# Performance work log

Hardware: AMD Instinct MI355X
Metric: run time of the kernel (lower is better)

## Reference

```python
"""Hybrid bidirectional encoder trunk (DEPTH layers) applied to two request batches with the same weights.

Inputs:
  x_prompt (BATCH, SEQ, D_MODEL), x_sample (DEC_BATCH, DEC_SEQ, D_MODEL)
  c_prompt (BATCH, D_MODEL), c_sample (DEC_BATCH, D_MODEL)  per-sequence conditioning vectors
  per-layer weights stacked on a leading DEPTH axis.
Outputs: (y_prompt (BATCH, SEQ, D_MODEL), y_sample (DEC_BATCH, DEC_SEQ, D_MODEL)).

Each layer:
  h = RMSNorm(x) * (1 + scale1(c)) + shift1(c)
  one combined input projection h @ w_in, columns partitioned among three parallel mixers:
    A: 2-D neighbourhood attention over the (ROWS x GRID_W) token grid, learned 2-D relative bias
    B: dilated sliding-window attention, head groups (128,1),(512,4),(2048,16), groups mixed by
       their softmax denominators
    C: differential attention (two softmax maps, learned lambda, per-head RMSNorm)
  each branch projected to D_MODEL, merged by per-channel sigmoid gates from h, one output projection,
  residual added through adaLN gate1(c);
  then h2 = RMSNorm(x) * (1 + scale2(c)) + shift2(c), squared-ReLU MLP, residual through gate2(c).
"""
import math
import jax, jax.numpy as jnp
from jax import lax
import numpy as np

D_MODEL = 2048
BATCH = 8
SEQ = 4096
DEPTH = 2
DEC_BATCH = 16
DEC_SEQ = 2048

HEAD_DIM = 128
ROPE_THETA = 500000.0
ROT_FRAC_DIV = 4
Q_BLOCK = 128
EPS = 1e-6
NEG = -1e30
GRID_W = 64
WIN_ROWS = 8
WIN_COLS = 16
NA_HEADS = 4
DIL_WINDOWS = (128, 512, 2048)
DILATIONS = (1, 4, 16)
DIL_GROUPS = 3
DIL_HEADS = 2
DIL_SPAN = DIL_WINDOWS[0] // (2 * DILATIONS[0])
DIFF_HEADS = 6
DIFF_QK_DIM = 64
DIFF_V_DIM = 2 * DIFF_QK_DIM
D_FF = 4 * D_MODEL
NA_W = NA_HEADS * HEAD_DIM
DIL_W = DIL_GROUPS * DIL_HEADS * HEAD_DIM
DIL_OUT_W = DIL_HEADS * HEAD_DIM
DIFF_QK_W = DIFF_HEADS * 2 * DIFF_QK_DIM
DIFF_V_W = DIFF_HEADS * DIFF_V_DIM
IN_COLS = 3 * NA_W + 3 * DIL_W + 2 * DIFF_QK_W + DIFF_V_W


def rms_norm(x, g):
    xf = x.astype(jnp.float32)
    y = xf * lax.rsqrt(jnp.mean(xf * xf, axis=-1, keepdims=True) + EPS)
    return (y * g.astype(jnp.float32)).astype(x.dtype)


def partial_rope(x, pos):
    rot = x.shape[-1] // ROT_FRAC_DIV
    half = rot // 2
    inv = ROPE_THETA ** (-jnp.arange(half, dtype=jnp.float32) / half)
    ang = pos.astype(jnp.float32)[:, None] * inv[None, :]
    cos, sin = jnp.cos(ang), jnp.sin(ang)
    xr = x[..., :rot].astype(jnp.float32)
    x1, x2 = xr[..., :half], xr[..., half:]
    xr = jnp.concatenate([x1 * cos - x2 * sin, x2 * cos + x1 * sin], axis=-1)
    return jnp.concatenate([xr.astype(x.dtype), x[..., rot:]], axis=-1)


def neighbourhood_attention(q, k, v, rpb):
    B, H, S, dh = q.shape
    rows = S // GRID_W
    kh, kw = min(WIN_ROWS, rows), WIN_COLS
    qg = q.reshape(B, H, rows, GRID_W, dh)
    kg = k.reshape(B, H, rows, GRID_W, dh)
    vg = v.reshape(B, H, rows, GRID_W, dh)
    r_ids = jnp.arange(rows)
    c_ids = jnp.arange(GRID_W)
    row_start = jnp.clip(r_ids - kh // 2, 0, rows - kh)
    col_start = jnp.clip(c_ids - kw // 2, 0, GRID_W - kw)
    col_idx = col_start[:, None] + jnp.arange(kw)[None, :]
    dc = col_idx - c_ids[:, None]
    bias_c = rpb[:, :, dc + WIN_COLS - 1]
    scale = dh ** -0.5

    def one_row(rr):
        rs = row_start[rr]
        q_row = lax.dynamic_index_in_dim(qg, rr, axis=2, keepdims=False)
        k_band = lax.dynamic_slice_in_dim(kg, rs, kh, axis=2)
        v_band = lax.dynamic_slice_in_dim(vg, rs, kh, axis=2)
        k_sel = k_band[:, :, :, col_idx]
        v_sel = v_band[:, :, :, col_idx]
        s = jnp.einsum('bhwd,bhrwkd->bhwrk', q_row, k_sel,
                       preferred_element_type=jnp.float32) * scale
        dr = rs + jnp.arange(kh) - rr
        bias = bias_c[:, dr + WIN_ROWS - 1].transpose(0, 2, 1, 3)
        s = s + bias[None].astype(jnp.float32)
        p = jax.nn.softmax(s.reshape(B, H, GRID_W, kh * kw), axis=-1)
        p = p.reshape(B, H, GRID_W, kh, kw).astype(v.dtype)
        return jnp.einsum('bhwrk,bhrwkd->bhwd', p, v_sel)

    out = lax.map(one_row, r_ids)
    return out.transpose(1, 2, 0, 3, 4).reshape(B, H, S, dh)


def dilated_attention(q, k, v):
    B, G, Hg, S, dh = q.shape
    nblk = S // Q_BLOCK
    offs = jnp.arange(-DIL_SPAN, DIL_SPAN + 1)
    dil = jnp.array(DILATIONS, dtype=jnp.int32)
    scale = dh ** -0.5
    take_g = jax.vmap(lambda kk, ii: jnp.take(kk, ii, axis=2), in_axes=(1, 0), out_axes=1)

    def one_block(i):
        t = i * Q_BLOCK + jnp.arange(Q_BLOCK)
        idx = t[None, :, None] + dil[:, None, None] * offs[None, None, :]
        valid = (idx >= 0) & (idx < S)
        idxc = jnp.clip(idx, 0, S - 1)
        qb = lax.dynamic_slice_in_dim(q, i * Q_BLOCK, Q_BLOCK, axis=3)
        kb = take_g(k, idxc)
        vb = take_g(v, idxc)
        s = jnp.einsum('bghqd,bghqnd->bghqn', qb, kb,
                       preferred_element_type=jnp.float32) * scale
        s = jnp.where(valid[None, :, None], s, NEG)
        lse = jax.nn.logsumexp(s, axis=-1)
        p = jnp.exp(s - lse[..., None])
        o = jnp.einsum('bghqn,bghqnd->bghqd', p.astype(v.dtype), vb,
                       preferred_element_type=jnp.float32)
        alpha = jax.nn.softmax(lse, axis=1)
        return jnp.sum(alpha[..., None] * o, axis=1).astype(v.dtype)

    out = lax.map(one_block, jnp.arange(nblk))
    return out.transpose(1, 2, 0, 3, 4).reshape(B, Hg, S, dh)


def diff_attention(q, k, v, lam):
    B, H, _, S, dc = q.shape
    nblk = S // Q_BLOCK
    scale = dc ** -0.5
    qblocks = jnp.moveaxis(q.reshape(B, H, 2, nblk, Q_BLOCK, dc), 3, 0)

    def one_block(qb):
        s = jnp.einsum('bhcqd,bhckd->bhcqk', qb, k,
                       preferred_element_type=jnp.float32) * scale
        p = jax.nn.softmax(s, axis=-1)
        a = p[:, :, 0] - lam * p[:, :, 1]
        return jnp.einsum('bhqk,bhkd->bhqd', a.astype(v.dtype), v)

    out = lax.map(one_block, qblocks)
    return out.transpose(1, 2, 0, 3, 4).reshape(B, H, S, v.shape[-1])


def encoder_layer(x, c, layer_idx, norm1_g, w_ada, b_ada, w_in, qn_a, kn_a, rpb_a,
                  qn_b, kn_b, qn_c, kn_c, lam_q1, lam_k1, lam_q2, lam_k2, subln_c,
                  w_br_a, w_br_b, w_br_c, w_gate, b_gate, w_out, norm2_g, w_ff1, w_ff2):
    B, S, _ = x.shape
    pos = jnp.arange(S)
    mod = (jax.nn.silu(c) @ w_ada + b_ada).astype(x.dtype)[:, None, :]
    sh1, sc1, g1, sh2, sc2, g2 = jnp.split(mod, 6, axis=-1)

    h = rms_norm(x, norm1_g) * (1 + sc1) + sh1
    z = h @ w_in
    widths = [NA_W, NA_W, NA_W, DIL_W, DIL_W, DIL_W, DIFF_QK_W, DIFF_QK_W]
    splits = [int(s) for s in np.cumsum(widths)]
    qa, ka, va, qb, kb, vb, qc, kc, vc = jnp.split(z, splits, axis=-1)

    to_na = lambda t: t.reshape(B, S, NA_HEADS, HEAD_DIM).transpose(0, 2, 1, 3)
    oa = neighbourhood_attention(rms_norm(to_na(qa), qn_a), rms_norm(to_na(ka), kn_a),
                                 to_na(va), rpb_a)

    to_dil = lambda t: t.reshape(B, S, DIL_GROUPS, DIL_HEADS, HEAD_DIM).transpose(0, 2, 3, 1, 4)
    ob = dilated_attention(partial_rope(rms_norm(to_dil(qb), qn_b), pos),
                           partial_rope(rms_norm(to_dil(kb), kn_b), pos),
                           to_dil(vb))

    to_diff = lambda t: t.reshape(B, S, DIFF_HEADS, 2, DIFF_QK_DIM).transpose(0, 2, 3, 1, 4)
    lam_init = 0.8 - 0.6 * math.exp(-0.3 * layer_idx)
    lam = (jnp.exp(jnp.sum(lam_q1.astype(jnp.float32) * lam_k1.astype(jnp.float32)))
           - jnp.exp(jnp.sum(lam_q2.astype(jnp.float32) * lam_k2.astype(jnp.float32)))
           + lam_init)
    vcs = vc.reshape(B, S, DIFF_HEADS, DIFF_V_DIM).transpose(0, 2, 1, 3)
    oc = diff_attention(partial_rope(rms_norm(to_diff(qc), qn_c), pos),
                        partial_rope(rms_norm(to_diff(kc), kn_c), pos), vcs, lam)
    oc = rms_norm(oc, subln_c) * (1.0 - lam_init)

    ya = oa.transpose(0, 2, 1, 3).reshape(B, S, NA_W) @ w_br_a
    yb = ob.transpose(0, 2, 1, 3).reshape(B, S, DIL_OUT_W) @ w_br_b
    yc = oc.transpose(0, 2, 1, 3).reshape(B, S, DIFF_V_W) @ w_br_c
    ga, gb, gc = jnp.split(jax.nn.sigmoid(h @ w_gate + b_gate), 3, axis=-1)
    x = x + g1 * ((ga * ya + gb * yb + gc * yc) @ w_out)

    h2 = rms_norm(x, norm2_g) * (1 + sc2) + sh2
    f = jnp.square(jax.nn.relu(h2 @ w_ff1)) @ w_ff2
    return x + g2 * f


def setup_inputs(seed: int = 0) -> dict:
    key = jax.random.key(seed)
    ks = jax.random.split(key, 29)

    def nrm(i, shape, scale):
        return jax.random.normal(ks[i], shape, jnp.float32) * scale

    D = D_MODEL
    return {
        "x_prompt": nrm(0, (BATCH, SEQ, D), 1.0),
        "x_sample": nrm(1, (DEC_BATCH, DEC_SEQ, D), 1.0),
        "c_prompt": nrm(2, (BATCH, D), 1.0),
        "c_sample": nrm(3, (DEC_BATCH, D), 1.0),
        "norm1_g": 1.0 + nrm(4, (DEPTH, D), 0.05),
        "w_ada": nrm(5, (DEPTH, D, 6 * D), 0.5 * D ** -0.5),
        "b_ada": nrm(6, (DEPTH, 6 * D), 0.02),
        "w_in": nrm(7, (DEPTH, D, IN_COLS), D ** -0.5),
        "qn_a": 1.0 + nrm(8, (DEPTH, HEAD_DIM), 0.05),
        "kn_a": 1.0 + nrm(9, (DEPTH, HEAD_DIM), 0.05),
        "rpb_a": nrm(10, (DEPTH, NA_HEADS, 2 * WIN_ROWS - 1, 2 * WIN_COLS - 1), 0.5),
        "qn_b": 1.0 + nrm(11, (DEPTH, HEAD_DIM), 0.05),
        "kn_b": 1.0 + nrm(12, (DEPTH, HEAD_DIM), 0.05),
        "qn_c": 1.0 + nrm(13, (DEPTH, DIFF_QK_DIM), 0.05),
        "kn_c": 1.0 + nrm(14, (DEPTH, DIFF_QK_DIM), 0.05),
        "lam_q1": nrm(15, (DEPTH, DIFF_QK_DIM), 0.1),
        "lam_k1": nrm(16, (DEPTH, DIFF_QK_DIM), 0.1),
        "lam_q2": nrm(17, (DEPTH, DIFF_QK_DIM), 0.1),
        "lam_k2": nrm(18, (DEPTH, DIFF_QK_DIM), 0.1),
        "subln_c": 1.0 + nrm(19, (DEPTH, DIFF_V_DIM), 0.05),
        "w_br_a": nrm(20, (DEPTH, NA_W, D), NA_W ** -0.5),
        "w_br_b": nrm(21, (DEPTH, DIL_OUT_W, D), DIL_OUT_W ** -0.5),
        "w_br_c": nrm(22, (DEPTH, DIFF_V_W, D), DIFF_V_W ** -0.5),
        "w_gate": nrm(23, (DEPTH, D, 3 * D), D ** -0.5),
        "b_gate": nrm(24, (DEPTH, 3 * D), 0.02),
        "w_out": nrm(25, (DEPTH, D, D), D ** -0.5),
        "norm2_g": 1.0 + nrm(26, (DEPTH, D), 0.05),
        "w_ff1": nrm(27, (DEPTH, D, D_FF), D ** -0.5),
        "w_ff2": nrm(28, (DEPTH, D_FF, D), D_FF ** -0.5),
    }


def reference(x_prompt, x_sample, c_prompt, c_sample, norm1_g, w_ada, b_ada, w_in,
              qn_a, kn_a, rpb_a, qn_b, kn_b, qn_c, kn_c, lam_q1, lam_k1, lam_q2, lam_k2,
              subln_c, w_br_a, w_br_b, w_br_c, w_gate, b_gate, w_out, norm2_g, w_ff1, w_ff2):
    y_prompt, y_sample = x_prompt, x_sample
    for l in range(DEPTH):
        p = (norm1_g[l], w_ada[l], b_ada[l], w_in[l], qn_a[l], kn_a[l], rpb_a[l],
             qn_b[l], kn_b[l], qn_c[l], kn_c[l], lam_q1[l], lam_k1[l], lam_q2[l], lam_k2[l],
             subln_c[l], w_br_a[l], w_br_b[l], w_br_c[l], w_gate[l], b_gate[l], w_out[l],
             norm2_g[l], w_ff1[l], w_ff2[l])
        y_prompt = encoder_layer(y_prompt, c_prompt, l, *p)
        y_sample = encoder_layer(y_sample, c_sample, l, *p)
    return (y_prompt, y_sample)
```

## Files before the change

kernel.hip:

```cpp
#include <hip/hip_runtime.h>
#include <hip/hip_bf16.h>
#include <cstdio>
#include <cstdint>
#include <cmath>
namespace pg8 {
#define PG8_LAS __attribute__((address_space(3)))
typedef unsigned short bf16_t;
typedef short bf16x8 __attribute__((ext_vector_type(8)));
typedef float f32x4 __attribute__((ext_vector_type(4)));
typedef unsigned u32x4 __attribute__((ext_vector_type(4)));
constexpr int BM = 256, BK = 64, HALF = 128, HTB = HALF * BK * 2  , STAGE_BYTES = 8 * HTB, NXCD = 8, WGM = 8;

__host__ __device__ __forceinline__ int lds_byte(int r, int c) { const int st = (r >> 4) * 2 + (c >> 5), rr = r & 15, cc = c & 31, ob = rr * 64 + cc * 2; return st * 1024 + (ob ^ (((ob >> 9) & 1) << 5)); }
__host__ __device__ __forceinline__ void stage_rc(int b, int& R, int& C) { const int st = b / 1024, sb = b % 1024, swz = sb ^ (((sb >> 9) & 1) << 5); R = (st >> 1) * 16 + swz / 64; C = (st & 1) * 32 + (swz % 64) / 2; }
__host__ __device__ __forceinline__ int perm32(int rho) { const int n = rho >> 4, i = rho & 15; return 8 * (i >> 2) + 4 * n + (i & 3); }

struct Unit { int pm, pn; };
struct Gemm { const bf16_t* A; const bf16_t* Bt; int M, N, K; };

struct StaticOrder {
    int nM, nN, nwg, G, c;
    __host__ __device__ void init(int M, int N, int G_, int c_) { nM = M / BM; nN = N / BM; nwg = nM * nN; G = G_; c = c_; }
    __host__ __device__ bool next(int i, Unit& u) const {
        const long L = (long)i * G + c; if (L >= nwg) return false;
        int wgid = (int)L; { const int q = nwg / NXCD, r = nwg % NXCD, xcd = wgid % NXCD, off = wgid / NXCD; wgid = (xcd < r ? xcd * (q + 1) : r * (q + 1) + (xcd - r) * q) + off; }
        const int nig = WGM * nN, gid = wgid / nig, fm = gid * WGM, gsz = (nM - fm) < WGM ? (nM - fm) : WGM;
        u.pm = fm + ((wgid % nig) % gsz); u.pn = (wgid % nig) / gsz; return true;
    }
    __device__ __forceinline__ void a_ready(const Unit&) const {}
    __device__ __forceinline__ void done(const Unit&) const {}
};

typedef float f32x2 __attribute__((ext_vector_type(2)));
typedef __bf16 bf16x2v __attribute__((ext_vector_type(2)));
typedef unsigned u32x2 __attribute__((ext_vector_type(2)));
__device__ __forceinline__ unsigned cvt_pk_bf16(float lo, float hi) { f32x2 v = {lo, hi}; bf16x2v b = __builtin_convertvector(v, bf16x2v); return __builtin_bit_cast(unsigned, b); }
__device__ __forceinline__ float sigm(float x) { return fmaxf(__builtin_amdgcn_rcpf(1.0f + __expf(-x)), 1e-30f); }

struct EpiIn {
    static constexpr bool PERM = true, AFTER_DRAIN = false, HAS_MID = false; static constexpr int MID_T0 = -1, MID_T1 = -1;
    bf16_t* Z; bf16_t* G; const float* bgate;
    __device__ __forceinline__ void operator()(const f32x4 (&acc)[2][2][4][2], const Unit& u, int wr, int wc, int fr, int fq) const {
        const int row0 = u.pm * BM + wr * 64 + fr; const bool gate = u.pn >= 24;
        const int col0 = (gate ? u.pn - 24 : u.pn) * BM + wc * 32 + 8 * fq; bf16_t* base = gate ? G : Z;
        f32x4 bv[2][2];
#pragma unroll
        for (int bj = 0; bj < 2; ++bj)
#pragma unroll
            for (int n = 0; n < 2; ++n) bv[bj][n] = gate ? *(const f32x4*)(bgate + col0 + bj * HALF + 4 * n) : (f32x4){0.f, 0.f, 0.f, 0.f};
#pragma unroll
        for (int ai = 0; ai < 2; ++ai)
#pragma unroll
            for (int m = 0; m < 4; ++m) { bf16_t* rowp = base + (size_t)(row0 + ai * HALF + m * 16) * 6144 + col0;
#pragma unroll
                for (int bj = 0; bj < 2; ++bj) { f32x4 v0 = acc[ai][bj][m][0] + bv[bj][0], v1 = acc[ai][bj][m][1] + bv[bj][1];
                    if (gate) { v0 = (f32x4){sigm(v0[0]), sigm(v0[1]), sigm(v0[2]), sigm(v0[3])}; v1 = (f32x4){sigm(v1[0]), sigm(v1[1]), sigm(v1[2]), sigm(v1[3])}; }
                    u32x4 w; w.x = cvt_pk_bf16(v0[0], v0[1]); w.y = cvt_pk_bf16(v0[2], v0[3]); w.z = cvt_pk_bf16(v1[0], v1[1]); w.w = cvt_pk_bf16(v1[2], v1[3]);
                    *(u32x4*)(rowp + bj * HALF) = w; } }
    }
};
struct EpiRelu2 {
    static constexpr bool PERM = true, AFTER_DRAIN = false, HAS_MID = false; static constexpr int MID_T0 = -1, MID_T1 = -1;
    bf16_t* O; int ldc;
    __device__ __forceinline__ void operator()(const f32x4 (&acc)[2][2][4][2], const Unit& u, int wr, int wc, int fr, int fq) const {
        const int row0 = u.pm * BM + wr * 64 + fr, col0 = u.pn * BM + wc * 32 + 8 * fq;
#pragma unroll
        for (int ai = 0; ai < 2; ++ai)
#pragma unroll
            for (int m = 0; m < 4; ++m) { bf16_t* rowp = O + (size_t)(row0 + ai * HALF + m * 16) * ldc + col0;
#pragma unroll
                for (int bj = 0; bj < 2; ++bj) { f32x4 v0 = acc[ai][bj][m][0], v1 = acc[ai][bj][m][1];
#pragma unroll
                    for (int e = 0; e < 4; ++e) { const float a0 = v0[e] > 0.f ? v0[e] : 0.f, a1 = v1[e] > 0.f ? v1[e] : 0.f; v0[e] = a0 * a0; v1[e] = a1 * a1; }
                    u32x4 w; w.x = cvt_pk_bf16(v0[0], v0[1]); w.y = cvt_pk_bf16(v0[2], v0[3]); w.z = cvt_pk_bf16(v1[0], v1[1]); w.w = cvt_pk_bf16(v1[2], v1[3]);
                    *(u32x4*)(rowp + bj * HALF) = w; } }
    }
};
struct EpiRes {
    static constexpr bool PERM = false, AFTER_DRAIN = false, HAS_MID = false; static constexpr int MID_T0 = -1, MID_T1 = -1;
    const float* xin; float* xout; const float* gbase; int seq0, tshift;
    __device__ __forceinline__ void operator()(const f32x4 (&acc)[2][2][4][2], const Unit& u, int wr, int wc, int fr, int fq) const {
        const int row0 = u.pm * BM + wr * 64 + fr, col0 = u.pn * BM + wc * 32 + 4 * fq;
        const float* gp = gbase + (size_t)(seq0 + ((u.pm * BM) >> tshift)) * 12288 + col0;
        f32x4 gv[2][2];
#pragma unroll
        for (int bj = 0; bj < 2; ++bj)
#pragma unroll
            for (int n = 0; n < 2; ++n) gv[bj][n] = *(const f32x4*)(gp + bj * HALF + n * 16);
#pragma unroll
        for (int ai = 0; ai < 2; ++ai)
#pragma unroll
            for (int m = 0; m < 4; ++m) { const size_t off = (size_t)(row0 + ai * HALF + m * 16) * 2048 + col0;
#pragma unroll
                for (int bj = 0; bj < 2; ++bj)
#pragma unroll
                    for (int n = 0; n < 2; ++n) { const f32x4 xi = *(const f32x4*)(xin + off + bj * HALF + n * 16);
                        *(f32x4*)(xout + off + bj * HALF + n * 16) = xi + gv[bj][n] * acc[ai][bj][m][n]; } }
    }
};
template <int MODE> struct EpiBr {
    static constexpr bool PERM = false, AFTER_DRAIN = false, HAS_MID = false; static constexpr int MID_T0 = -1, MID_T1 = -1;
    float* T; bf16_t* MRG; const bf16_t* Gt; int gcol0;
    __device__ __forceinline__ void operator()(const f32x4 (&acc)[2][2][4][2], const Unit& u, int wr, int wc, int fr, int fq) const {
        const int row0 = u.pm * BM + wr * 64 + fr, col0 = u.pn * BM + wc * 32 + 4 * fq;
#pragma unroll
        for (int ai = 0; ai < 2; ++ai)
#pragma unroll
            for (int m = 0; m < 4; ++m) { const size_t row = (size_t)(row0 + ai * HALF + m * 16);
#pragma unroll
                for (int bj = 0; bj < 2; ++bj)
#pragma unroll
                    for (int n = 0; n < 2; ++n) { const int col = col0 + bj * HALF + n * 16;
                        const u32x2 gw = *(const u32x2*)(Gt + row * 6144 + gcol0 + col);
                        const f32x4 g = {__uint_as_float(gw.x << 16), __uint_as_float(gw.x & 0xffff0000u), __uint_as_float(gw.y << 16), __uint_as_float(gw.y & 0xffff0000u)};
                        f32x4 v = g * acc[ai][bj][m][n];
                        if (MODE >= 1) v = v + *(const f32x4*)(T + row * 2048 + col);
                        if (MODE <= 1) *(f32x4*)(T + row * 2048 + col) = v;
                        else { u32x2 w; w.x = cvt_pk_bf16(v[0], v[1]); w.y = cvt_pk_bf16(v[2], v[3]); *(u32x2*)(MRG + row * 2048 + col) = w; } } }
    }
};

struct EpiBrM {
    static constexpr bool PERM = false, AFTER_DRAIN = false, HAS_MID = true; static constexpr int MID_T0 = 8, MID_T1 = 12;
    bf16_t* MRG; const bf16_t* Gt;
    __device__ __forceinline__ static f32x4 ld4(const bf16_t* p) { const u32x2 w = *(const u32x2*)p;
        return (f32x4){__uint_as_float(w.x << 16), __uint_as_float(w.x & 0xffff0000u), __uint_as_float(w.y << 16), __uint_as_float(w.y & 0xffff0000u)}; }
    __device__ __forceinline__ void mid(f32x4 (&acc)[2][2][4][2], const Unit& u, int t, int wr, int wc, int fr, int fq) const {
        int row0 = u.pm * BM + wr * 64 + fr, col0 = u.pn * BM + wc * 32 + 4 * fq; const int gprev = t == MID_T0 ? 0 : 2048;
        asm volatile("" : "+v"(row0), "+v"(col0));
#pragma unroll
        for (int ai = 0; ai < 2; ++ai)
#pragma unroll
            for (int m = 0; m < 4; ++m) { const bf16_t* gp = Gt + (unsigned)((row0 + ai * HALF + m * 16) * 6144 + gprev + col0);
#pragma unroll
                for (int bj = 0; bj < 2; ++bj) {
#pragma unroll
                    for (int n = 0; n < 2; ++n) { const f32x4 a = ld4(gp + bj * HALF + n * 16), b = ld4(gp + 2048 + bj * HALF + n * 16);
                        const f32x4 r = {a[0] * __builtin_amdgcn_rcpf(b[0]), a[1] * __builtin_amdgcn_rcpf(b[1]), a[2] * __builtin_amdgcn_rcpf(b[2]), a[3] * __builtin_amdgcn_rcpf(b[3])};
                        acc[ai][bj][m][n] = acc[ai][bj][m][n] * r; }
                    asm volatile("" ::: "memory"); } }
    }
    __device__ __forceinline__ void operator()(const f32x4 (&acc)[2][2][4][2], const Unit& u, int wr, int wc, int fr, int fq) const {
        const int row0 = u.pm * BM + wr * 64 + fr, col0 = u.pn * BM + wc * 32 + 4 * fq;
#pragma unroll
        for (int ai = 0; ai < 2; ++ai)
#pragma unroll
            for (int m = 0; m < 4; ++m) { const size_t row = (size_t)(row0 + ai * HALF + m * 16);
#pragma unroll
                for (int bj = 0; bj < 2; ++bj)
#pragma unroll
                    for (int n = 0; n < 2; ++n) { const int col = col0 + bj * HALF + n * 16;
                        const f32x4 v = ld4(Gt + row * 6144 + 4096 + col) * acc[ai][bj][m][n];
                        u32x2 w; w.x = cvt_pk_bf16(v[0], v[1]); w.y = cvt_pk_bf16(v[2], v[3]); *(u32x2*)(MRG + row * 2048 + col) = w; } }
    }
};

template <class Epi, class Sched, bool ALIGN_EPI = false, bool SP2 = false>
__device__ __forceinline__ void gemm_phase(PG8_LAS unsigned char* lds, const Gemm g, const Sched& S, const Epi& E) {
    int tid_ = threadIdx.x; asm volatile("" : "+v"(tid_));
    const int tid = tid_, wid = __builtin_amdgcn_readfirstlane(tid >> 6), lane = tid & 63, wr = wid >> 2, wc = wid & 3, fr = lane & 15, fq = lane >> 4;
    const int K = g.K, nt = K / BK;
    unsigned voffA[2], voffB[2];
#pragma unroll
    for (int i = 0; i < 2; ++i) { int R, C; stage_rc(tid * 16 + i * 8192, R, C); const int Rb = Epi::PERM ? ((R & ~31) + perm32(R & 31)) : R;
        voffA[i] = (unsigned)(R * K + C) * 2u; voffB[i] = (unsigned)(Rb * K + C) * 2u; }
    const size_t kstep = (size_t)(BK * 2);
    const size_t hstep = (size_t)HALF * K * 2;
    const size_t tstep = 2 * hstep;
    const unsigned ldsw = (unsigned)wid * 1024u;
    const int aoff = lds_byte(wr * 64 + fr, fq * 8), boff = lds_byte(wc * 32 + fr, fq * 8);
#define PG8_SA(b, h) (((b) * 2 + (h)) * HTB)
#define PG8_SB(b, h) ((4 + (b) * 2 + (h)) * HTB)
#define PG8_STAGE(bufoff, gbase, voff) do { _Pragma("unroll") for (int _i = 0; _i < 2; ++_i) \
        __builtin_amdgcn_global_load_lds((const unsigned*)((const char*)(gbase) + (voff)[_i]), (PG8_LAS unsigned*)(lds + (bufoff) + ldsw + _i * 8192), 16, 0, 0); } while (0)
#define PG8_LDA(dst, b, h) do { _Pragma("unroll") for (int m = 0; m < 4; ++m) _Pragma("unroll") for (int k = 0; k < 2; ++k) dst[m][k] = *(const PG8_LAS bf16x8*)(lds + PG8_SA(b, h) + aoff + m * 2048 + k * 1024); } while (0)
#define PG8_LDB(dst, b, h) do { _Pragma("unroll") for (int n = 0; n < 2; ++n) _Pragma("unroll") for (int k = 0; k < 2; ++k) dst[n][k] = *(const PG8_LAS bf16x8*)(lds + PG8_SB(b, h) + boff + n * 2048 + k * 1024); } while (0)
#define PG8_MMA(ai, bj, At, Bt) do { __builtin_amdgcn_s_setprio(1); _Pragma("unroll") for (int m = 0; m < 4; ++m) _Pragma("unroll") for (int n = 0; n < 2; ++n) _Pragma("unroll") for (int k = 0; k < 2; ++k) \
        acc[ai][bj][m][n] = __builtin_amdgcn_mfma_f32_16x16x32_bf16(Bt[n][k], At[m][k], acc[ai][bj][m][n], 0, 0, 0); __builtin_amdgcn_s_setprio(0); } while (0)
#define PG8_WAIT_V(n) asm volatile("s_waitcnt vmcnt(" #n ")" ::: "memory")
#define PG8_WAIT_L(n) asm volatile("s_waitcnt lgkmcnt(" #n ")" ::: "memory")
#define PG8_BAR __builtin_amdgcn_s_barrier()
#define PG8_SCHED __builtin_amdgcn_sched_barrier(0)
    Unit cur, nxt; int ui = 0;
    if (!S.next(0, cur)) return;
    f32x4 acc[2][2][4][2];
#pragma unroll
    for (int a = 0; a < 2; ++a)
#pragma unroll
        for (int b = 0; b < 2; ++b)
#pragma unroll
            for (int m = 0; m < 4; ++m)
#pragma unroll
                for (int n = 0; n < 2; ++n) acc[a][b][m][n] = (f32x4){0.f, 0.f, 0.f, 0.f};
    bf16x8 At[4][2], B0[2][2], B1[2][2];
    const char* cA = (const char*)g.A + (size_t)cur.pm * tstep; const char* cB = (const char*)g.Bt + (size_t)cur.pn * tstep;
    S.a_ready(cur);
    if constexpr (SP2) {
        PG8_STAGE(PG8_SB(0, 0), cB, voffB); PG8_STAGE(PG8_SB(0, 1), cB + hstep, voffB); PG8_STAGE(PG8_SA(0, 0), cA, voffA); PG8_STAGE(PG8_SA(0, 1), cA + hstep, voffA);
        if (wr == 1) PG8_BAR;
        PG8_WAIT_V(2); PG8_BAR;
        PG8_STAGE(PG8_SB(1, 0), cB + kstep, voffB); PG8_STAGE(PG8_SA(1, 0), cA + kstep, voffA); PG8_STAGE(PG8_SB(1, 1), cB + hstep + kstep, voffB);
        PG8_WAIT_V(6); PG8_BAR;
    } else {
        PG8_STAGE(PG8_SB(0, 0), cB, voffB); PG8_STAGE(PG8_SA(0, 0), cA, voffA); PG8_STAGE(PG8_SB(0, 1), cB + hstep, voffB); PG8_STAGE(PG8_SA(0, 1), cA + hstep, voffA);
        if (wr == 1) PG8_BAR;
        PG8_WAIT_V(4); PG8_BAR;
        PG8_STAGE(PG8_SB(1, 0), cB + kstep, voffB); PG8_STAGE(PG8_SA(1, 0), cA + kstep, voffA); PG8_STAGE(PG8_SB(1, 1), cB + hstep + kstep, voffB);
        PG8_WAIT_V(6); PG8_BAR;
    }
    for (;;) {
        const bool has_next = S.next(ui + 1, nxt);
        const char* nA = has_next ? (const char*)g.A + (size_t)nxt.pm * tstep : cA; const char* nB = has_next ? (const char*)g.Bt + (size_t)nxt.pn * tstep : cB;
#pragma unroll 1
        for (int t = 0; t < nt; t += 2) {
            if constexpr (Epi::HAS_MID) { if (t == Epi::MID_T0 || t == Epi::MID_T1) E.mid(acc, cur, t, wr, wc, fr, fq); }
            const bool last = (t == nt - 2);
            const char* a1 = cA + (size_t)(t + 1) * kstep;
            const char* a2 = last ? nA : cA + (size_t)(t + 2) * kstep; const char* b2 = last ? nB : cB + (size_t)(t + 2) * kstep;
            const char* a3 = a2 + kstep; const char* b3 = b2 + kstep;
            if (last && has_next) S.a_ready(nxt);
            if constexpr (SP2) {
            PG8_LDB(B0, 0, 0); PG8_LDB(B1, 0, 1); PG8_SCHED; PG8_LDA(At, 0, 0); PG8_STAGE(PG8_SA(1, 1), a1 + hstep, voffA);
            PG8_WAIT_V(8); PG8_WAIT_L(0); PG8_BAR; PG8_MMA(0, 0, At, B0); PG8_MMA(0, 1, At, B1); PG8_BAR; PG8_SCHED;
            PG8_LDA(At, 0, 1); PG8_STAGE(PG8_SB(0, 0), b2, voffB); PG8_STAGE(PG8_SB(0, 1), b2 + hstep, voffB); PG8_STAGE(PG8_SA(0, 0), a2, voffA);
            PG8_WAIT_V(8); PG8_WAIT_L(0); PG8_BAR; PG8_MMA(1, 0, At, B0); PG8_MMA(1, 1, At, B1); PG8_BAR; PG8_SCHED;
            PG8_LDB(B0, 1, 0); PG8_LDB(B1, 1, 1); PG8_SCHED; PG8_LDA(At, 1, 0); PG8_STAGE(PG8_SA(0, 1), a2 + hstep, voffA);
            PG8_WAIT_V(8); PG8_WAIT_L(0); PG8_BAR; PG8_MMA(0, 0, At, B0); PG8_MMA(0, 1, At, B1); PG8_BAR; PG8_SCHED;
            PG8_LDA(At, 1, 1); PG8_STAGE(PG8_SB(1, 0), b3, voffB); PG8_STAGE(PG8_SB(1, 1), b3 + hstep, voffB); PG8_STAGE(PG8_SA(1, 0), a3, voffA);
            PG8_WAIT_V(8); PG8_WAIT_L(0); PG8_BAR; PG8_MMA(1, 0, At, B0); PG8_MMA(1, 1, At, B1); PG8_BAR; PG8_SCHED;
            } else {
            PG8_LDB(B0, 0, 0); PG8_SCHED; PG8_LDA(At, 0, 0); PG8_STAGE(PG8_SA(1, 1), a1 + hstep, voffA);
            PG8_WAIT_L(8); PG8_BAR; PG8_WAIT_L(0); PG8_MMA(0, 0, At, B0); PG8_BAR; PG8_SCHED;
            PG8_LDB(B1, 0, 1); PG8_STAGE(PG8_SB(0, 0), b2, voffB);
            PG8_BAR; PG8_WAIT_L(0); PG8_MMA(0, 1, At, B1); PG8_BAR;
            PG8_LDA(At, 0, 1); PG8_STAGE(PG8_SA(0, 0), a2, voffA);
            PG8_BAR; PG8_WAIT_L(0); PG8_MMA(1, 0, At, B0); PG8_BAR; PG8_SCHED;
            PG8_STAGE(PG8_SB(0, 1), b2 + hstep, voffB);
            PG8_WAIT_V(6); PG8_BAR; PG8_MMA(1, 1, At, B1); PG8_BAR;
            PG8_LDB(B0, 1, 0); PG8_SCHED; PG8_LDA(At, 1, 0); PG8_STAGE(PG8_SA(0, 1), a2 + hstep, voffA);
            PG8_WAIT_L(8); PG8_BAR; PG8_WAIT_L(0); PG8_MMA(0, 0, At, B0); PG8_BAR; PG8_SCHED;
            PG8_LDB(B1, 1, 1); PG8_STAGE(PG8_SB(1, 0), b3, voffB);
            PG8_BAR; PG8_WAIT_L(0); PG8_MMA(0, 1, At, B1); PG8_BAR;
            PG8_LDA(At, 1, 1); PG8_STAGE(PG8_SA(1, 0), a3, voffA);
            PG8_BAR; PG8_WAIT_L(0); PG8_MMA(1, 0, At, B0); PG8_BAR; PG8_SCHED;
            PG8_STAGE(PG8_SB(1, 1), b3 + hstep, voffB);
            PG8_WAIT_V(6); PG8_BAR; PG8_MMA(1, 1, At, B1); PG8_BAR;
            }
        }
        if constexpr (ALIGN_EPI) { if (wr == 0) PG8_BAR; }
        if constexpr (!Epi::AFTER_DRAIN) { E(acc, cur, wr, wc, fr, fq); S.done(cur); }
        if (!has_next) break;
#pragma unroll
        for (int a = 0; a < 2; ++a)
#pragma unroll
            for (int b = 0; b < 2; ++b)
#pragma unroll
                for (int m = 0; m < 4; ++m)
#pragma unroll
                    for (int n = 0; n < 2; ++n) acc[a][b][m][n] = (f32x4){0.f, 0.f, 0.f, 0.f};
        cur = nxt; cA = nA; cB = nB; ++ui;
        if constexpr (ALIGN_EPI) { if (wr == 1) PG8_BAR; }
    }
    PG8_WAIT_V(0);
    if constexpr (!ALIGN_EPI) { if (wr == 0) PG8_BAR; }
    PG8_BAR;
    if constexpr (Epi::AFTER_DRAIN) { E.fused(acc, cur, wr, wc, fr, fq, lds, wid, lane); S.done(cur); }
#undef PG8_SA
#undef PG8_SB
#undef PG8_STAGE
#undef PG8_LDA
#undef PG8_LDB
#undef PG8_MMA
#undef PG8_WAIT_V
#undef PG8_WAIT_L
#undef PG8_BAR
#undef PG8_SCHED
}
}

constexpr int NWAVES = 8;
constexpr int DM = 2048, NSEQ = 24, MTOT = 65536, DFF = 8192, INC = 6144;
#ifndef MK_CH
#define MK_CH 16384
#endif
constexpr int CH = MK_CH;
constexpr int NCHUNK = MTOT / CH;
constexpr float EPS = 1e-6f, LOG2E = 1.4426950408889634f, LN2 = 0.6931471805599453f;
constexpr float QS128 = 0.08838834764831845f * LOG2E, QS64 = 0.125f * LOG2E;
constexpr float NEGB = -1e30f;

constexpr size_t MiB = 1u << 20;
constexpr size_t WS_CTL = 0, CTL_ZERO_BYTES = 1 * MiB;
constexpr size_t WS_MOD = 1 * MiB;
constexpr size_t WS_ROPEB = 4 * MiB, WS_ROPEC = WS_ROPEB + 512 * 1024;
constexpr size_t WS_LAM = 5 * MiB;
constexpr size_t WS_MODP = 6 * MiB;
constexpr size_t WS_W = 48 * MiB, W_LAYER = 126 * MiB;
constexpr size_t WO_IG = 0, WO_BRA = 48 * MiB, WO_BRB = 50 * MiB, WO_BRC = 51 * MiB, WO_OUT = 54 * MiB, WO_FF1 = 62 * MiB, WO_FF2 = 94 * MiB;
constexpr size_t WS_ACT = 304 * MiB;
constexpr size_t CHS = (size_t)CH;
constexpr size_t A_H = WS_ACT;
constexpr size_t A_Z = A_H + CHS * 2048 * 2;
constexpr size_t A_QK = A_Z + CHS * 6144 * 2;
constexpr size_t A_VT = A_QK + CHS * 4096 * 2;
constexpr size_t A_G = A_VT + CHS * 2048 * 2;
constexpr size_t A_OA = A_G + CHS * 6144 * 2;
constexpr size_t A_OB = A_OA + CHS * 512 * 2;
constexpr size_t A_OC = A_OB + CHS * 256 * 2;
constexpr size_t WS_END = A_OC + CHS * 768 * 2;
constexpr size_t A_BTMP = A_Z;
constexpr size_t A_BLSE = A_BTMP + CHS * 768 * 2;
constexpr size_t A_CTMP = A_BLSE + CHS * 8 * 4;
static_assert(A_CTMP + CHS * 1536 * 4 <= A_QK, "attention temporaries fit in Z");
constexpr size_t A_TMPF = A_QK;
constexpr size_t A_U = A_Z;
static_assert(CHS * 8192 * 2 <= (A_VT - A_Z), "u fits in Z + QK");
constexpr int CW_BAR = 4096;
constexpr int CW_CHK = 65536;

constexpr int RING_OFF = 0, RING_BYTES = 131072;
constexpr int LDSCTL_OFF = RING_BYTES, MISC_OFF = LDSCTL_OFF + 320;
constexpr int LDS_BYTES = 147456;

#define GAS __attribute__((address_space(1)))
#define LAS __attribute__((address_space(3)))
typedef unsigned short bf16;
typedef unsigned v4u __attribute__((ext_vector_type(4)));
typedef unsigned v2u __attribute__((ext_vector_type(2)));
typedef float f32x4 __attribute__((ext_vector_type(4)));
typedef float f32x16 __attribute__((ext_vector_type(16)));
typedef short bf16x8 __attribute__((ext_vector_type(8)));
typedef GAS unsigned gu32;
#define LDS_WAIT() asm volatile("s_waitcnt lgkmcnt(0)" ::: "memory")
#define VM_WAIT() asm volatile("s_waitcnt vmcnt(0)" ::: "memory")
__device__ __forceinline__ unsigned pk2(float lo, float hi) { return pg8::cvt_pk_bf16(lo, hi); }
__device__ __forceinline__ float bflo(unsigned w) { return __uint_as_float(w << 16); }
__device__ __forceinline__ float bfhi(unsigned w) { return __uint_as_float(w & 0xffff0000u); }
__device__ __forceinline__ float bf1(bf16 b) { return __uint_as_float((unsigned)b << 16); }
__device__ __forceinline__ float wave_sum(float v) {
#pragma unroll
    for (int o = 1; o < 64; o <<= 1) v += __shfl_xor(v, o);
    return v;
}
#define XB_TMO      128
#define XB_XCNT(j)  (256  + 64 * (j))
#define XB_XSUB(j)  (1280 + 64 * (j))
#define XB_XGEN(j)  (2304 + 64 * (j))
#define XB_TOP      3328
#define XB_TOPGEN   3392
#define XCD_BAR_WORDS 3456
#define XB_SPIN_CAP (1u << 18)

__device__ __forceinline__ unsigned xb_ld(unsigned* p)              { return __hip_atomic_load(p, __ATOMIC_RELAXED, __HIP_MEMORY_SCOPE_AGENT); }
__device__ __forceinline__ unsigned xb_add(unsigned* p, unsigned v) { return __hip_atomic_fetch_add(p, v, __ATOMIC_RELAXED, __HIP_MEMORY_SCOPE_AGENT); }
__device__ __forceinline__ unsigned xb_xcc_id() { return (unsigned)__builtin_amdgcn_s_getreg((3 << 11) | 20) & 0xFu; }
#define XB_SPIN(cond, bar) do { unsigned _sp = 0; while (cond) { __builtin_amdgcn_s_sleep(1); \
    if ((++_sp & 255u) == 0u) { if (xb_ld(&(bar)[XB_TMO])) break; if (_sp > XB_SPIN_CAP) { atomicAdd(&(bar)[XB_TMO], 1u); break; } } } } while (0)

struct XcdBarrier {
    unsigned* bar; unsigned x;
    volatile LAS unsigned* st;
};

__device__ __forceinline__ XcdBarrier xcd_barrier_post(unsigned* bar, volatile LAS unsigned* st) {
    XcdBarrier b; b.bar = bar; b.x = xb_xcc_id(); b.st = st;
    if (threadIdx.x == 0) (void)xb_add(&bar[XB_XCNT(b.x)], 1u);
    return b;
}
__device__ __forceinline__ void xcd_barrier_complete(unsigned* bar, unsigned x, unsigned& nloc, unsigned& nx) {
    const unsigned G = gridDim.x * gridDim.y * gridDim.z;
    unsigned sum, cnt, mine, sp = 0u;
    for (;;) {
        sum = 0u; cnt = 0u; mine = 0u;
#pragma unroll
        for (unsigned j = 0; j < 16; ++j) { const unsigned c = xb_ld(&bar[XB_XCNT(j)]); sum += c; cnt += (c > 0u) ? 1u : 0u; mine = (j == x) ? c : mine; }
        if (sum == G) break;
        __builtin_amdgcn_s_sleep(1);
        if ((++sp & 255u) == 0u) { if (xb_ld(&bar[XB_TMO])) break; if (sp > XB_SPIN_CAP) { atomicAdd(&bar[XB_TMO], 1u); break; } }
    }
    nloc = mine > 0u ? mine : 1u; nx = cnt > 0u ? cnt : 1u;
}

__device__ __forceinline__ void xcd_barrier(const XcdBarrier& b) {
    asm volatile("s_waitcnt vmcnt(0)" ::: "memory");
    __syncthreads();
    if (threadIdx.x == 0) {
        unsigned* bar = b.bar;
        __builtin_amdgcn_s_waitcnt(0);
        unsigned nloc = b.st[0], nx = b.st[1];
        if (nloc == 0u) { xcd_barrier_complete(bar, b.x, nloc, nx); b.st[0] = nloc; b.st[1] = nx; }
        const unsigned old = xb_add(&bar[XB_XSUB(b.x)], 1u);
        const unsigned gen = old / nloc;
        if (old + 1u == (gen + 1u) * nloc) {
            __builtin_amdgcn_fence(__ATOMIC_RELEASE, "agent");
            asm volatile("s_waitcnt vmcnt(0)" ::: "memory");
            const unsigned og = xb_add(&bar[XB_TOP], 1u);
            const unsigned tg = og / nx;
            if (og + 1u == (tg + 1u) * nx) xb_add(&bar[XB_TOPGEN], 1u);
            else XB_SPIN(xb_ld(&bar[XB_TOPGEN]) == tg, bar);
            __builtin_amdgcn_fence(__ATOMIC_ACQUIRE, "agent");
            xb_add(&bar[XB_XGEN(b.x)], 1u);
            asm volatile("s_waitcnt vmcnt(0)" ::: "memory");
        } else {
            XB_SPIN(xb_ld(&bar[XB_XGEN(b.x)]) == gen, bar);
            __builtin_amdgcn_fence(__ATOMIC_ACQUIRE, "agent");
            asm volatile("s_waitcnt vmcnt(0)" ::: "memory");
        }
    }
    __syncthreads();
}

struct Args { const float* in[29]; float* out; unsigned char* ws; };
typedef const __attribute__((address_space(4))) unsigned long long* kargp_t;
struct AL {
    __device__ __forceinline__ static kargp_t kp() { kargp_t p = (kargp_t)__builtin_amdgcn_kernarg_segment_ptr(); asm volatile("" : "+s"(p)); return p; }
    __device__ __forceinline__ const float* in(int i) const { return (const float*)kp()[i]; }
    __device__ __forceinline__ float* out() const { return (float*)kp()[29]; }
    __device__ __forceinline__ unsigned char* ws() const { return (unsigned char*)kp()[30]; } };
enum { I_XP = 0, I_XS, I_CP, I_CS, I_N1G, I_WADA, I_BADA, I_WIN, I_QNA, I_KNA, I_RPB, I_QNB, I_KNB, I_QNC, I_KNC, I_LQ1, I_LK1, I_LQ2, I_LK2, I_SUBLN,
       I_WBRA, I_WBRB, I_WBRC, I_WGATE, I_BGATE, I_WOUT, I_N2G, I_WFF1, I_WFF2 };

__device__ __forceinline__ void phase_modp(const AL& a, LAS unsigned char* lds, int tid, int lane, int wave) {
    LAS float* sil = (LAS float*)lds;
    const float* wada = a.in(I_WADA); float* modp = (float*)(a.ws() + WS_MODP);
    for (int it = blockIdx.x; it < 256; it += gridDim.x) {
        const int l = it >> 7, ks = (it >> 3) & 15, cg = it & 7, k0 = ks * 128;
        for (int e = tid; e < 24 * 128; e += NWAVES * 64) { const int b = e >> 7, kk = e & 127;
            const float c = b < 8 ? a.in(I_CP)[b * 2048 + k0 + kk] : a.in(I_CS)[(b - 8) * 2048 + k0 + kk];
            sil[e] = c / (1.0f + __expf(-c)); }
        __syncthreads();
        const int n0 = cg * 1536 + wave * 192 + 3 * lane;
        float acc[24][3];
#pragma unroll
        for (int b = 0; b < 24; ++b) { acc[b][0] = 0.f; acc[b][1] = 0.f; acc[b][2] = 0.f; }
        const float* wp = wada + ((size_t)l * 2048 + k0) * 12288 + n0;
#pragma unroll 4
        for (int kk = 0; kk < 128; ++kk) {
            const float w0 = wp[(size_t)kk * 12288], w1 = wp[(size_t)kk * 12288 + 1], w2 = wp[(size_t)kk * 12288 + 2];
#pragma unroll
            for (int b = 0; b < 24; ++b) { const float s = sil[b * 128 + kk]; acc[b][0] += s * w0; acc[b][1] += s * w1; acc[b][2] += s * w2; }
        }
#pragma unroll
        for (int b = 0; b < 24; ++b) { float* o = modp + ((size_t)(ks * 2 + l) * 24 + b) * 12288 + n0; o[0] = acc[b][0]; o[1] = acc[b][1]; o[2] = acc[b][2]; }
        __syncthreads();
    }
}
__device__ __forceinline__ void p0_transpose_item(const float* W, int K, int N, bf16* WT, int row_off, LAS float* scr, int item, int lane, int ldk = 0, int koff = 0) {
    if (ldk == 0) ldk = K;
    const int nblk = N / 32, kb = item / nblk, nb = item % nblk, k0 = 64 * kb, n0 = 32 * nb;
#pragma unroll 8
    for (int i = 0; i < 32; ++i) { const int kk = 2 * i + (lane >> 5); scr[kk * 33 + (lane & 31)] = W[(size_t)(k0 + kk) * N + n0 + (lane & 31)]; }
    LDS_WAIT(); asm volatile("" ::: "memory");
    const int c = lane & 7;
#pragma unroll
    for (int j = 0; j < 4; ++j) { const int n = (lane >> 3) + 8 * j; const LAS float* s = scr + (8 * c) * 33 + n;
        v4u o; o.x = pk2(s[0 * 33], s[1 * 33]); o.y = pk2(s[2 * 33], s[3 * 33]); o.z = pk2(s[4 * 33], s[5 * 33]); o.w = pk2(s[6 * 33], s[7 * 33]);
        *(GAS v4u*)(WT + (size_t)(row_off + n0 + n) * ldk + koff + k0 + 8 * c) = o; }
    LDS_WAIT(); asm volatile("" ::: "memory");
}
__device__ __forceinline__ void phase_pro2(const AL& a, LAS unsigned char* lds, int tid, int lane, int wave, int G) {
    const int gt = blockIdx.x * (NWAVES * 64) + tid, NGT = G * NWAVES * 64;
    { float* mod = (float*)(a.ws() + WS_MOD); const float* modp = (const float*)(a.ws() + WS_MODP); const float* bada = a.in(I_BADA);
      for (int i = gt; i < 2 * 24 * 12288; i += NGT) { const int l = i / (24 * 12288), n = i % 12288; float s = bada[l * 12288 + n];
#pragma unroll
          for (int ks = 0; ks < 16; ++ks) s += modp[(size_t)ks * (2 * 24 * 12288) + i];
          mod[i] = s; } }
    { float2* rb = (float2*)(a.ws() + WS_ROPEB); float2* rc = (float2*)(a.ws() + WS_ROPEC);
      for (int i = gt; i < 4096 * 24; i += NGT) { const int pos = i / 24, j = i % 24; const bool isb = j < 16; const int ii = isb ? j : j - 16; const double half = isb ? 16.0 : 8.0;
          const double inv = exp(-(double)ii / half * 13.122363377404328);
          const double rev = (double)pos * inv * 0.15915494309189535;
          const float fr = (float)(rev - floor(rev));
          const float2 v = make_float2(__builtin_amdgcn_cosf(fr), __builtin_amdgcn_sinf(fr));
          if (isb) rb[pos * 16 + ii] = v; else rc[pos * 8 + ii] = v; } }
    if (gt < 2) { const int l = gt; float s1 = 0.f, s2 = 0.f;
        for (int i = 0; i < 64; ++i) { s1 += a.in(I_LQ1)[l * 64 + i] * a.in(I_LK1)[l * 64 + i]; s2 += a.in(I_LQ2)[l * 64 + i] * a.in(I_LK2)[l * 64 + i]; }
        const float lam_init = 0.8f - 0.6f * expf(-0.3f * (float)l);
        ((float*)(a.ws() + WS_LAM))[l] = expf(s1) - expf(s2) + lam_init;
        float gq = 0.f, gk = 0.f;
        for (int i = 0; i < 64; ++i) { gq = fmaxf(gq, fabsf(a.in(I_QNC)[l * 64 + i])); gk = fmaxf(gk, fabsf(a.in(I_KNC)[l * 64 + i])); }
        ((float*)(a.ws() + WS_LAM))[2 + l] = 8.0f * LOG2E * gq * gk * 1.02f; }
    LAS float* scr = (LAS float*)(lds + RING_OFF + wave * 16384);
    const int gw = blockIdx.x * NWAVES + wave, NGW = G * NWAVES;
    constexpr int I_IN = 32 * 192, I_BA = 8 * 64, I_BB = 4 * 64, I_BC = 12 * 64, I_OU = 32 * 64, I_F1 = 32 * 256, I_F2 = 128 * 64;
    constexpr int PER_L = 2 * I_IN + I_BA + I_BB + I_BC + I_OU + I_F1 + I_F2;
    for (int it = gw; it < 2 * PER_L; it += NGW) {
        const int l = it / PER_L; int r = it % PER_L; unsigned char* wl = a.ws() + WS_W + (size_t)l * W_LAYER;
        if (r < I_IN) { p0_transpose_item(a.in(I_WIN) + (size_t)l * 2048 * 6144, 2048, 6144, (bf16*)(wl + WO_IG), 0, scr, r, lane); continue; } r -= I_IN;
        if (r < I_IN) { p0_transpose_item(a.in(I_WGATE) + (size_t)l * 2048 * 6144, 2048, 6144, (bf16*)(wl + WO_IG), 6144, scr, r, lane); continue; } r -= I_IN;
        if (r < I_BA) { p0_transpose_item(a.in(I_WBRA) + (size_t)l * 512 * 2048, 512, 2048, (bf16*)(wl + WO_BRA), 0, scr, r, lane, 1536, 0); continue; } r -= I_BA;
        if (r < I_BB) { p0_transpose_item(a.in(I_WBRB) + (size_t)l * 256 * 2048, 256, 2048, (bf16*)(wl + WO_BRA), 0, scr, r, lane, 1536, 512); continue; } r -= I_BB;
        if (r < I_BC) { p0_transpose_item(a.in(I_WBRC) + (size_t)l * 768 * 2048, 768, 2048, (bf16*)(wl + WO_BRA), 0, scr, r, lane, 1536, 768); continue; } r -= I_BC;
        if (r < I_OU) { p0_transpose_item(a.in(I_WOUT) + (size_t)l * 2048 * 2048, 2048, 2048, (bf16*)(wl + WO_OUT), 0, scr, r, lane); continue; } r -= I_OU;
        if (r < I_F1) { p0_transpose_item(a.in(I_WFF1) + (size_t)l * 2048 * 8192, 2048, 8192, (bf16*)(wl + WO_FF1), 0, scr, r, lane); continue; } r -= I_F1;
        p0_transpose_item(a.in(I_WFF2) + (size_t)l * 8192 * 2048, 8192, 2048, (bf16*)(wl + WO_FF2), 0, scr, r, lane);
    }
}

__device__ __forceinline__ void phase_norm(const float* xsrc, const float* gn, const float* modl, int sh_off, int sc_off, int seq0, int tshift, bf16* H, int gw, int NGW, int lane) {
    for (int blk = gw; blk < CH / 8; blk += NGW) {
        const int r0 = blk * 8; const float* mo = modl + (size_t)(seq0 + (r0 >> tshift)) * 12288;
        f32x4 A[8], B[8];
#pragma unroll
        for (int j = 0; j < 8; ++j) { const int c = 4 * lane + 256 * j; const f32x4 g = *(const f32x4*)(gn + c), sc = *(const f32x4*)(mo + sc_off + c); A[j] = g * (1.0f + sc); B[j] = *(const f32x4*)(mo + sh_off + c); }
        for (int r = 0; r < 8; r += 2) {
            const f32x4* xr0 = (const f32x4*)(xsrc + (size_t)(r0 + r) * 2048) + lane; const f32x4* xr1 = xr0 + 512; f32x4 v0[8], v1[8]; float s0 = 0.f, s1 = 0.f;
#pragma unroll
            for (int j = 0; j < 8; ++j) { v0[j] = xr0[64 * j]; v1[j] = xr1[64 * j]; }
#pragma unroll
            for (int j = 0; j < 8; ++j) { s0 += (v0[j].x * v0[j].x + v0[j].y * v0[j].y) + (v0[j].z * v0[j].z + v0[j].w * v0[j].w); s1 += (v1[j].x * v1[j].x + v1[j].y * v1[j].y) + (v1[j].z * v1[j].z + v1[j].w * v1[j].w); }
            const float rstd0 = rsqrtf(wave_sum(s0) * (1.0f / 2048.0f) + EPS), rstd1 = rsqrtf(wave_sum(s1) * (1.0f / 2048.0f) + EPS);
            v2u* o8 = (v2u*)(H + (size_t)(r0 + r) * 2048) + lane;
#pragma unroll
            for (int j = 0; j < 8; ++j) { const f32x4 o = v0[j] * rstd0 * A[j] + B[j]; v2u w; w.x = pk2(o.x, o.y); w.y = pk2(o.z, o.w); o8[64 * j] = w; }
#pragma unroll
            for (int j = 0; j < 8; ++j) { const f32x4 o = v1[j] * rstd1 * A[j] + B[j]; v2u w; w.x = pk2(o.x, o.y); w.y = pk2(o.z, o.w); o8[512 + 64 * j] = w; }
        }
    }
}
__device__ __forceinline__ int perm_tok(int p, int dsh, int Lsh) { return dsh == 0 ? p : (((p & ((1 << Lsh) - 1)) << dsh) + (p >> Lsh)); }
__device__ __forceinline__ void prep_qk_item(const bf16* Z, bf16* QK, const AL& a, int l, int item, int S, int tshift, int lane) {
    const int slot = item & 31, rb = item >> 5;
    int srccol, dstcol, dsh = 0, kind = 0; const float* gain; float scale = 1.f;
    if (slot < 4) { srccol = 128 * slot; dstcol = 128 * slot; gain = a.in(I_QNA) + l * 128; scale = QS128; }
    else if (slot < 8) { const int j = slot - 4; srccol = 512 + 128 * j; dstcol = 512 + 128 * j; gain = a.in(I_KNA) + l * 128; }
    else if (slot < 14) { const int j = slot - 8; srccol = 1536 + 128 * j; dstcol = 1024 + 128 * j; kind = 1; gain = a.in(I_QNB) + l * 128; scale = QS128; dsh = 2 * (j >> 1); }
    else if (slot < 20) { const int j = slot - 14; srccol = 2304 + 128 * j; dstcol = 1792 + 128 * j; kind = 1; gain = a.in(I_KNB) + l * 128; dsh = 2 * (j >> 1); }
    else if (slot < 26) { const int j = slot - 20; srccol = 3840 + 128 * j; dstcol = 2560 + 128 * j; kind = 2; gain = a.in(I_QNC) + l * 64; scale = QS64; }
    else { const int j = slot - 26; srccol = 4608 + 128 * j; dstcol = 3328 + 128 * j; kind = 2; gain = a.in(I_KNC) + l * 64; }
    const int sub = lane & 15, Lsh = tshift - dsh;
    float g[8];
#pragma unroll
    for (int e = 0; e < 8; ++e) g[e] = gain[((8 * sub) & (kind == 2 ? 63 : 127)) + e];
    const float2* ropeB = (const float2*)(a.ws() + WS_ROPEB); const float2* ropeC = (const float2*)(a.ws() + WS_ROPEC);
    const int RS = kind == 1 ? 2 : 1, subg = kind == 1 ? sub : (sub & 7);
    const bool roper = kind != 0 && subg < 2 * RS, first = subg < RS; const int ib = 8 * (subg & (RS - 1));
    for (int p4 = 0; p4 < 16; p4 += 4) {
        v4u w[4]; int tt[4]; float2 cs[4][8];
#pragma unroll
        for (int q = 0; q < 4; ++q) { const int orow = rb * 64 + (p4 + q) * 4 + (lane >> 4), sl = orow >> tshift, p = orow & (S - 1);
            tt[q] = perm_tok(p, dsh, Lsh);
            w[q] = *(const v4u*)(Z + (size_t)((sl << tshift) + tt[q]) * 6144 + srccol + 8 * sub); }
        if (roper) {
#pragma unroll
            for (int q = 0; q < 4; ++q) { const float2* tab = kind == 1 ? ropeB + tt[q] * 16 + ib : ropeC + tt[q] * 8 + ib;
#pragma unroll
                for (int e = 0; e < 8; ++e) cs[q][e] = tab[e]; } }
#pragma unroll
        for (int q = 0; q < 4; ++q) { const int orow = rb * 64 + (p4 + q) * 4 + (lane >> 4);
            float y[8] = {bflo(w[q].x), bfhi(w[q].x), bflo(w[q].y), bfhi(w[q].y), bflo(w[q].z), bfhi(w[q].z), bflo(w[q].w), bfhi(w[q].w)};
            float ss = 0.f;
#pragma unroll
            for (int e = 0; e < 8; ++e) ss += y[e] * y[e];
            ss += __shfl_xor(ss, 1); ss += __shfl_xor(ss, 2); ss += __shfl_xor(ss, 4);
            if (kind != 2) ss += __shfl_xor(ss, 8);
            const float rstd = rsqrtf(ss * (kind == 2 ? (1.0f / 64.0f) : (1.0f / 128.0f)) + EPS);
#pragma unroll
            for (int e = 0; e < 8; ++e) y[e] = y[e] * rstd * g[e];
            if (kind != 0) {
                float pr[8];
#pragma unroll
                for (int e = 0; e < 8; ++e) pr[e] = __shfl_xor(y[e], RS);
                if (roper) {
#pragma unroll
                    for (int e = 0; e < 8; ++e) y[e] = first ? y[e] * cs[q][e].x - pr[e] * cs[q][e].y : y[e] * cs[q][e].x + pr[e] * cs[q][e].y; }
            }
            v4u o; o.x = pk2(y[0] * scale, y[1] * scale); o.y = pk2(y[2] * scale, y[3] * scale); o.z = pk2(y[4] * scale, y[5] * scale); o.w = pk2(y[6] * scale, y[7] * scale);
            *(v4u*)(QK + (size_t)orow * 4096 + dstcol + 8 * sub) = o; }
    }
}
struct VtItem { int srccol, dsh, sl, p0, vrow; };
__device__ __forceinline__ VtItem vt_decode(int item, int S, int tshift) {
    const int dh = item & 1, vh = (item >> 1) & 15, pb = item >> 5; VtItem v; v.dsh = 0;
    if (vh < 4) v.srccol = 1024 + 128 * vh; else if (vh < 10) { const int j = vh - 4; v.srccol = 3072 + 128 * j; v.dsh = 2 * (j >> 1); } else v.srccol = 5376 + 128 * (vh - 10);
    v.srccol += 64 * dh; const int o0 = pb * 64; v.sl = o0 >> tshift; v.p0 = o0 & (S - 1); v.vrow = (v.sl * 16 + vh) * 128 + 64 * dh; return v;
}
__device__ __forceinline__ void vt_load(const bf16* Z, const VtItem& v, int tshift, v4u (&w)[8], int lane) {
    const int Lsh = tshift - v.dsh;
#pragma unroll
    for (int pass = 0; pass < 8; ++pass) { const int i = pass * 8 + (lane >> 3), c8 = lane & 7, t = perm_tok(v.p0 + i, v.dsh, Lsh);
        w[pass] = *(const v4u*)(Z + (size_t)((v.sl << tshift) + t) * 6144 + v.srccol + 8 * c8); }
}
__device__ __forceinline__ void vt_store(bf16* VT, const VtItem& v, int S, const v4u (&w)[8], LAS unsigned short* T, int lane) {
#pragma unroll
    for (int pass = 0; pass < 8; ++pass) { const int i = pass * 8 + (lane >> 3), c8 = lane & 7;
        LAS unsigned short* tp = T + (8 * c8) * 68 + i;
        tp[0 * 68] = (unsigned short)(w[pass].x & 0xffffu); tp[1 * 68] = (unsigned short)(w[pass].x >> 16); tp[2 * 68] = (unsigned short)(w[pass].y & 0xffffu); tp[3 * 68] = (unsigned short)(w[pass].y >> 16);
        tp[4 * 68] = (unsigned short)(w[pass].z & 0xffffu); tp[5 * 68] = (unsigned short)(w[pass].z >> 16); tp[6 * 68] = (unsigned short)(w[pass].w & 0xffffu); tp[7 * 68] = (unsigned short)(w[pass].w >> 16); }
    LDS_WAIT(); asm volatile("" ::: "memory");
#pragma unroll
    for (int pass = 0; pass < 16; ++pass) { const int d = pass * 4 + (lane >> 4), c4 = lane & 15;
        const v2u x = *(const LAS v2u*)(T + d * 68 + 4 * c4);
        *(v2u*)(VT + (size_t)(v.vrow + d) * S + v.p0 + 4 * c4) = x; }
    LDS_WAIT(); asm volatile("" ::: "memory");
}
__device__ __forceinline__ void phase_prep(const AL& a, int l, LAS unsigned char* lds, int S, int tshift, int gw, int NGW, int wave, int lane) {
    const bf16* Z = (const bf16*)(a.ws() + A_Z); bf16* QK = (bf16*)(a.ws() + A_QK); bf16* VT = (bf16*)(a.ws() + A_VT);
    for (int it = gw; it < (CH / 64) * 32; it += NGW) prep_qk_item(Z, QK, a, l, it, S, tshift, lane);
    LAS unsigned short* T = (LAS unsigned short*)(lds + RING_OFF + wave * 16384);
    { int it = gw; const int NIT = (CH / 64) * 32;
      if (it < NIT) { VtItem cur = vt_decode(it, S, tshift); v4u w[8]; vt_load(Z, cur, tshift, w, lane);
          for (;;) { const int nx = it + NGW; const bool more = nx < NIT; VtItem nv = cur; v4u wn[8];
              if (more) { nv = vt_decode(nx, S, tshift); vt_load(Z, nv, tshift, wn, lane); }
              vt_store(VT, cur, S, w, T, lane);
              if (!more) break;
              cur = nv; it = nx;
#pragma unroll
              for (int i = 0; i < 8; ++i) w[i] = wn[i]; } } }
}

namespace att {
#define MFMA32(a, b, c) __builtin_amdgcn_mfma_f32_32x32x16_bf16((a), (b), (c), 0, 0, 0)
__device__ __forceinline__ float ex2(float x) { return __builtin_amdgcn_exp2f(x); }
struct MaskNone { static constexpr bool MASKED = false; __device__ __forceinline__ float operator()(float v, int) const { return v; } };
struct MaskB { static constexpr bool MASKED = true; int dq;
    __device__ __forceinline__ float operator()(float v, int koff) const { const int d = dq + koff; return (d >= -64 && d <= 64) ? v : NEGB; } };
struct MaskA { static constexpr bool MASKED = true; const LAS float* brow; int kc0, qc, cs;
    __device__ __forceinline__ float operator()(float v, int koff) const { const int kc = kc0 + koff; int di = kc - qc + 15; di = di < 0 ? 0 : (di > 30 ? 30 : di);
        const float b = brow[di]; return (kc >= cs && kc < cs + 16) ? v + b : NEGB; } };

template <int NK, class MaskFn>
__device__ __forceinline__ void tile_step(const bf16* Kt, const bf16* VTt, int S, const bf16x8 (&qf)[NK], f32x16 (&o)[4], float& m, float& l, int lane, const MaskFn& mf) {
    const int r32 = lane & 31, hi = lane >> 5;
    const int pim = (r32 & 19) | ((r32 & 4) << 1) | ((r32 & 8) >> 1);
    const bf16* kp = Kt + (size_t)pim * 4096 + 8 * hi;
    bf16x8 kf[NK];
#pragma unroll
    for (int d0 = 0; d0 < NK; ++d0) kf[d0] = *(const bf16x8*)(kp + 16 * d0);
    bf16x8 vf[4][2];
    const bf16* vp = VTt + (size_t)r32 * S + 8 * hi;
#pragma unroll
    for (int db = 0; db < 4; ++db)
#pragma unroll
        for (int s2 = 0; s2 < 2; ++s2) vf[db][s2] = *(const bf16x8*)(vp + (size_t)(32 * db) * S + 16 * s2);
    f32x16 s;
#pragma unroll
    for (int r = 0; r < 16; ++r) s[r] = 0.f;
#pragma unroll
    for (int d0 = 0; d0 < NK; ++d0) s = MFMA32(kf[d0], qf[d0], s);
    float mx = NEGB;
#pragma unroll
    for (int r = 0; r < 16; ++r) { s[r] = mf(s[r], 16 * (r >> 3) + 8 * hi + (r & 7)); mx = fmaxf(mx, s[r]); }
    mx = fmaxf(mx, __shfl_xor(mx, 32));
    const float mn = fmaxf(m, mx), alpha = ex2(m - mn);
    float ps = 0.f;
#pragma unroll
    for (int r = 0; r < 16; ++r) { float p = ex2(s[r] - mn); if (MaskFn::MASKED) p = s[r] <= -1e29f ? 0.f : p; s[r] = p; ps += p; }
    l = l * alpha + ps; m = mn;
    if (!__all(alpha == 1.0f)) {
#pragma unroll
        for (int db = 0; db < 4; ++db)
#pragma unroll
            for (int r = 0; r < 16; ++r) o[db][r] *= alpha;
    }
    bf16x8 pf[2];
#pragma unroll
    for (int s2 = 0; s2 < 2; ++s2) { v4u w; w.x = pk2(s[8 * s2 + 0], s[8 * s2 + 1]); w.y = pk2(s[8 * s2 + 2], s[8 * s2 + 3]); w.z = pk2(s[8 * s2 + 4], s[8 * s2 + 5]); w.w = pk2(s[8 * s2 + 6], s[8 * s2 + 7]); pf[s2] = __builtin_bit_cast(bf16x8, w); }
#pragma unroll
    for (int db = 0; db < 4; ++db)
#pragma unroll
        for (int s2 = 0; s2 < 2; ++s2) o[db] = MFMA32(vf[db][s2], pf[s2], o[db]);
}
template <int NK> __device__ __forceinline__ void load_q(const bf16* Qp, bf16x8 (&qf)[NK], int lane) {
    const bf16* q = Qp + (size_t)(lane & 31) * 4096 + 8 * (lane >> 5);
#pragma unroll
    for (int d0 = 0; d0 < NK; ++d0) qf[d0] = *(const bf16x8*)(q + 16 * d0);
}
__device__ __forceinline__ void zero_o(f32x16 (&o)[4]) {
#pragma unroll
    for (int db = 0; db < 4; ++db)
#pragma unroll
        for (int r = 0; r < 16; ++r) o[db][r] = 0.f;
}
__device__ __forceinline__ void store_o_bf16(bf16* dst, const f32x16 (&o)[4], float inv, int hi) {
#pragma unroll
    for (int db = 0; db < 4; ++db)
#pragma unroll
        for (int g = 0; g < 4; ++g) { v2u w; w.x = pk2(o[db][4 * g] * inv, o[db][4 * g + 1] * inv); w.y = pk2(o[db][4 * g + 2] * inv, o[db][4 * g + 3] * inv);
            *(v2u*)(dst + 32 * db + 8 * g + 4 * hi) = w; }
}
__device__ __forceinline__ void store_o_f32(float* dst, const f32x16 (&o)[4], float inv, int hi) {
#pragma unroll
    for (int db = 0; db < 4; ++db)
#pragma unroll
        for (int g = 0; g < 4; ++g) { const f32x4 v = {o[db][4 * g] * inv, o[db][4 * g + 1] * inv, o[db][4 * g + 2] * inv, o[db][4 * g + 3] * inv};
            *(f32x4*)(dst + 32 * db + 8 * g + 4 * hi) = v; }
}
__device__ __forceinline__ void wave_c(const bf16* QK, const bf16* VT, float* CTMP, int sl, int map, int q0, int S, int tshift, int lane) {
    const size_t row0 = (size_t)sl << tshift; const int hi = lane >> 5;
    const bf16* Kp = QK + row0 * 4096 + 3328 + 64 * map;
    const bf16* Vp = VT + (size_t)((sl * 16 + 10 + (map >> 1)) * 128) * S;
    bf16x8 qf[4]; load_q<4>(QK + (row0 + q0) * 4096 + 2560 + 64 * map, qf, lane);
    f32x16 o[4]; zero_o(o); float m = NEGB, l = 0.f; const MaskNone mf;
    for (int kb = 0; kb < S; kb += 32) tile_step<4, MaskNone>(Kp + (size_t)kb * 4096, Vp + kb, S, qf, o, m, l, lane, mf);
    l += __shfl_xor(l, 32);
    store_o_f32(CTMP + (row0 + q0 + (lane & 31)) * 1536 + map * 128, o, 1.0f / l, hi);
}
__device__ __forceinline__ void wave_b(const bf16* QK, const bf16* VT, bf16* BTMP, float* BLSE, int sl, int slot, int p0, int S, int tshift, int lane) {
    const size_t row0 = (size_t)sl << tshift; const int hi = lane >> 5, dsh = 2 * (slot >> 1), Lsh = tshift - dsh;
    const bf16* Kp = QK + row0 * 4096 + 1792 + 128 * slot;
    const bf16* Vp = VT + (size_t)((sl * 16 + 4 + slot) * 128) * S;
    bf16x8 qf[8]; load_q<8>(QK + (row0 + p0) * 4096 + 1024 + 128 * slot, qf, lane);
    f32x16 o[4]; zero_o(o); float m = NEGB, l = 0.f;
    const int qp = p0 + (lane & 31);
#pragma unroll 1
    for (int ti = 0; ti < 5; ++ti) { const int kb = p0 - 64 + 32 * ti;
        if (kb < 0 || kb >= S || (kb >> Lsh) != (p0 >> Lsh)) continue;
        const MaskB mf{kb - qp};
        tile_step<8, MaskB>(Kp + (size_t)kb * 4096, Vp + kb, S, qf, o, m, l, lane, mf); }
    l += __shfl_xor(l, 32);
    const int t = perm_tok(qp, dsh, Lsh);
    store_o_bf16(BTMP + (row0 + t) * 768 + slot * 128, o, 1.0f / l, hi);
    if (hi == 0) BLSE[(row0 + t) * 8 + slot] = (__log2f(l) + m) * LN2;
}
__device__ __forceinline__ void wave_a(const bf16* QK, const bf16* VT, bf16* OA, const LAS float* btab, int sl, int h, int r, int qh, int S, int tshift, int lane) {
    const size_t row0 = (size_t)sl << tshift; const int hi = lane >> 5, rows = S >> 6;
    int rs = r - 4; rs = rs < 0 ? 0 : (rs > rows - 8 ? rows - 8 : rs);
    const bf16* Kp = QK + row0 * 4096 + 512 + 128 * h;
    const bf16* Vp = VT + (size_t)((sl * 16 + h) * 128) * S;
    const int q0 = r * 64 + 32 * qh, qc = 32 * qh + (lane & 31);
    int cs = qc - 8; cs = cs < 0 ? 0 : (cs > 48 ? 48 : cs);
    bf16x8 qf[8]; load_q<8>(QK + (row0 + q0) * 4096 + 128 * h, qf, lane);
    f32x16 o[4]; zero_o(o); float m = NEGB, l = 0.f;
#pragma unroll 1
    for (int ti = 0; ti < 16; ++ti) { const int j = ti >> 1, chh = ti & 1, kb = (rs + j) * 64 + 32 * chh;
        const MaskA mf{btab + (rs + j - r + 7) * 31, 32 * chh, qc, cs};
        tile_step<8, MaskA>(Kp + (size_t)kb * 4096, Vp + kb, S, qf, o, m, l, lane, mf); }
    l += __shfl_xor(l, 32);
    store_o_bf16(OA + (row0 + q0 + (lane & 31)) * 1536 + h * 128, o, 1.0f / l, hi);
}

constexpr int CST = 24576;
__device__ __forceinline__ void glds16(const void* gsrc, unsigned lds_dst) { unsigned keep;
    asm volatile("s_mov_b32 %0, m0\n\ts_mov_b32 m0, %2\n\ts_nop 0\n\tglobal_load_lds_dwordx4 %1, off\n\ts_mov_b32 m0, %0" : "=&s"(keep) : "v"(gsrc), "s"(lds_dst) : "memory"); }
__device__ __forceinline__ void c_dma(const bf16* Kp, const bf16* Vp, int S, int kb, unsigned sb, int wave, int lane) {
    { const int row = 8 * wave + (lane >> 3), c = (lane & 7) ^ ((row >> 1) & 7);
      glds16(Kp + (size_t)(kb + row) * 4096 + 8 * c, (unsigned)__builtin_amdgcn_readfirstlane(sb + wave * 1024)); }
#pragma unroll
    for (int jj = 0; jj < 2; ++jj) { const int j = wave + 8 * jj, row = 8 * j + (lane >> 3), c = (lane & 7) ^ ((row >> 1) & 7);
      glds16(Vp + (size_t)row * S + kb + 8 * c, (unsigned)__builtin_amdgcn_readfirstlane(sb + 8192 + j * 1024)); }
}
#define C_WAIT_BAR(N) asm volatile("s_waitcnt vmcnt(" #N ")\n\ts_barrier" ::: "memory")
__device__ __forceinline__ void unit_c_fast(const bf16* QK, const bf16* VT, float* CTMP, LAS unsigned char* ring, int sl, int map, int qb, int S, int tshift, int wave, int lane) {
    const size_t row0 = (size_t)sl << tshift; const int r32 = lane & 31, hi = lane >> 5, q0 = qb * 256 + 32 * wave;
    const bf16* Kp = QK + row0 * 4096 + 3328 + 64 * map;
    const bf16* Vp = VT + (size_t)((sl * 16 + 10 + (map >> 1)) * 128) * S;
    bf16x8 qf[4]; load_q<4>(QK + (row0 + q0) * 4096 + 2560 + 64 * map, qf, lane);
    const int pim = (r32 & 19) | ((r32 & 4) << 1) | ((r32 & 8) >> 1);
    int ka[4], va[4];
#pragma unroll
    for (int d0 = 0; d0 < 4; ++d0) ka[d0] = pim * 128 + (((2 * d0 + hi) ^ ((pim >> 1) & 7)) << 4);
#pragma unroll
    for (int x = 0; x < 4; ++x) va[x] = 8192 + r32 * 128 + (((2 * x + hi) ^ ((r32 >> 1) & 7)) << 4);
    f32x16 o[4]; zero_o(o); float l = 0.f;
    const int NT = S >> 6;
#pragma unroll
    for (int d0 = 0; d0 < 4; ++d0) asm volatile("" : "+v"(qf[d0]));
    asm volatile("s_waitcnt vmcnt(0)\n\ts_barrier" ::: "memory");
    const unsigned ring_a = (unsigned)(size_t)ring;
    c_dma(Kp, Vp, S, 0, ring_a, wave, lane); c_dma(Kp, Vp, S, 64, ring_a + CST, wave, lane);
    int st_cur = 0, st_nxt2 = 2 * CST;
#pragma unroll 1
    for (int t = 0; t < NT; ++t) {
        if (t + 1 < NT) C_WAIT_BAR(3); else C_WAIT_BAR(0);
        if (t + 2 < NT) c_dma(Kp, Vp, S, (t + 2) * 64, ring_a + st_nxt2, wave, lane);
        const LAS unsigned char* sb = ring + st_cur;
#pragma unroll
        for (int st = 0; st < 2; ++st) {
            bf16x8 kf[4];
#pragma unroll
            for (int d0 = 0; d0 < 4; ++d0) kf[d0] = *(const LAS bf16x8*)(sb + st * 4096 + ka[d0]);
            f32x16 s;
#pragma unroll
            for (int r = 0; r < 16; ++r) s[r] = 0.f;
#pragma unroll
            for (int d0 = 0; d0 < 4; ++d0) s = MFMA32(kf[d0], qf[d0], s);
            bf16x8 vf[4][2];
#pragma unroll
            for (int db = 0; db < 4; ++db)
#pragma unroll
                for (int s2 = 0; s2 < 2; ++s2) vf[db][s2] = *(const LAS bf16x8*)(sb + db * 4096 + va[2 * st + s2]);
#pragma unroll
            for (int r = 0; r < 16; ++r) { s[r] = ex2(s[r]); l += s[r]; }
            bf16x8 pf[2];
#pragma unroll
            for (int s2 = 0; s2 < 2; ++s2) { v4u w; w.x = pk2(s[8 * s2 + 0], s[8 * s2 + 1]); w.y = pk2(s[8 * s2 + 2], s[8 * s2 + 3]); w.z = pk2(s[8 * s2 + 4], s[8 * s2 + 5]); w.w = pk2(s[8 * s2 + 6], s[8 * s2 + 7]); pf[s2] = __builtin_bit_cast(bf16x8, w); }
#pragma unroll
            for (int db = 0; db < 4; ++db)
#pragma unroll
                for (int s2 = 0; s2 < 2; ++s2) o[db] = MFMA32(vf[db][s2], pf[s2], o[db]);
        }
        st_cur = st_cur == 2 * CST ? 0 : st_cur + CST; st_nxt2 = st_nxt2 == 2 * CST ? 0 : st_nxt2 + CST;
    }
    l += __shfl_xor(l, 32);
    store_o_f32(CTMP + (row0 + q0 + r32) * 1536 + map * 128, o, 1.0f / l, hi);
}
}

__device__ __forceinline__ void phase_attn(const AL& a, int l, LAS unsigned char* lds, int S, int tshift, int tid, int wave, int lane, int types = 7) {
    const bf16* QK = (const bf16*)(a.ws() + A_QK); const bf16* VT = (const bf16*)(a.ws() + A_VT);
    const int nqb = S >> 8, nseq = CH >> tshift;
    if (types & 1) { float* CTMP = (float*)(a.ws() + A_CTMP); const float cbound = ((const float*)(a.ws() + WS_LAM))[2 + l];
      const int G = gridDim.x, vid = (G % 8 == 0) ? (blockIdx.x % 8) * (G / 8) + blockIdx.x / 8 : blockIdx.x;
      if (cbound <= 64.0f) {
          for (int u = vid; u < nseq * 12 * nqb; u += G) { const int qb = u % nqb, map = (u / nqb) % 12, sl = u / (nqb * 12);
              att::unit_c_fast(QK, VT, CTMP, lds + RING_OFF, sl, map, qb, S, tshift, wave, lane); }
      } else {
          for (int u = vid; u < nseq * 12 * nqb; u += G) { const int qb = u % nqb, map = (u / nqb) % 12, sl = u / (nqb * 12);
              att::wave_c(QK, VT, CTMP, sl, map, qb * 256 + 32 * wave, S, tshift, lane); } } }
    if (types & 2) { bf16* OA = (bf16*)(a.ws() + A_OA); LAS float* btab = (LAS float*)(lds + RING_OFF);
      for (int u = blockIdx.x; u < nseq * 4 * nqb; u += gridDim.x) { const int qb = u % nqb, h = (u / nqb) % 4, sl = u / (nqb * 4);
          __syncthreads();
          for (int e = tid; e < 15 * 31; e += NWAVES * 64) btab[e] = a.in(I_RPB)[((size_t)(l * 4 + h) * 15) * 31 + e] * LOG2E;
          __syncthreads();
          att::wave_a(QK, VT, OA, btab, sl, h, 4 * qb + (wave >> 1), wave & 1, S, tshift, lane); } }
    if (types & 4) { bf16* BTMP = (bf16*)(a.ws() + A_BTMP); float* BLSE = (float*)(a.ws() + A_BLSE);
      for (int u = blockIdx.x; u < nseq * 6 * nqb; u += gridDim.x) { const int pb = u % nqb, slot = (u / nqb) % 6, sl = u / (nqb * 6);
          att::wave_b(QK, VT, BTMP, BLSE, sl, slot, pb * 256 + 32 * wave, S, tshift, lane); } }
}
__device__ __forceinline__ void phase_combine(const AL& a, int l, int gw, int NGW, int lane) {
    const bf16* BTMP = (const bf16*)(a.ws() + A_BTMP); const float* BLSE = (const float*)(a.ws() + A_BLSE); const float* CTMP = (const float*)(a.ws() + A_CTMP);
    bf16* OB = (bf16*)(a.ws() + A_OA) + 512; bf16* OC = (bf16*)(a.ws() + A_OA) + 768;
    const float lam = ((const float*)(a.ws() + WS_LAM))[l], lam_init = 0.8f - 0.6f * expf(-0.3f * (float)l);
    const float* subln = a.in(I_SUBLN) + l * 128;
    const int sub = lane & 15, d0 = 8 * sub;
    const int NIT = (CH / 4) * 8;
    if ((NGW & 7) == 0) {
        const int slot = gw & 7;
        if (slot < 2) { const int hg = slot;
            for (int it = gw; it < NIT; it += 2 * NGW) { const bool two = it + NGW < NIT;
                const size_t rowa = (size_t)(it >> 3) * 4 + (lane >> 4), rowb = two ? (size_t)((it + NGW) >> 3) * 4 + (lane >> 4) : rowa;
                float la[3], lb[3]; v4u xa[3], xb[3];
#pragma unroll
                for (int g = 0; g < 3; ++g) { la[g] = BLSE[rowa * 8 + 2 * g + hg]; lb[g] = BLSE[rowb * 8 + 2 * g + hg];
                    xa[g] = *(const v4u*)(BTMP + rowa * 768 + (2 * g + hg) * 128 + d0); xb[g] = *(const v4u*)(BTMP + rowb * 768 + (2 * g + hg) * 128 + d0); }
#pragma unroll
                for (int q = 0; q < 2; ++q) { if (q == 1 && !two) break;
                    const float l0 = q ? lb[0] : la[0], l1 = q ? lb[1] : la[1], l2 = q ? lb[2] : la[2]; const v4u a0 = q ? xb[0] : xa[0], a1 = q ? xb[1] : xa[1], a2 = q ? xb[2] : xa[2];
                    const float mx = fmaxf(l0, fmaxf(l1, l2)); float w0 = __expf(l0 - mx), w1 = __expf(l1 - mx), w2 = __expf(l2 - mx);
                    const float inv = 1.0f / (w0 + w1 + w2); w0 *= inv; w1 *= inv; w2 *= inv;
                    v4u o;
                    o.x = pk2(w0 * bflo(a0.x) + w1 * bflo(a1.x) + w2 * bflo(a2.x), w0 * bfhi(a0.x) + w1 * bfhi(a1.x) + w2 * bfhi(a2.x));
                    o.y = pk2(w0 * bflo(a0.y) + w1 * bflo(a1.y) + w2 * bflo(a2.y), w0 * bfhi(a0.y) + w1 * bfhi(a1.y) + w2 * bfhi(a2.y));
                    o.z = pk2(w0 * bflo(a0.z) + w1 * bflo(a1.z) + w2 * bflo(a2.z), w0 * bfhi(a0.z) + w1 * bfhi(a1.z) + w2 * bfhi(a2.z));
                    o.w = pk2(w0 * bflo(a0.w) + w1 * bflo(a1.w) + w2 * bflo(a2.w), w0 * bfhi(a0.w) + w1 * bfhi(a1.w) + w2 * bfhi(a2.w));
                    *(v4u*)(OB + (q ? rowb : rowa) * 1536 + hg * 128 + d0) = o; } }
        } else { const int h = slot - 2;
            const f32x4 g0 = *(const f32x4*)(subln + d0), g1 = *(const f32x4*)(subln + d0 + 4);
            for (int it = gw; it < NIT; it += 2 * NGW) { const bool two = it + NGW < NIT;
                const size_t rowa = (size_t)(it >> 3) * 4 + (lane >> 4), rowb = two ? (size_t)((it + NGW) >> 3) * 4 + (lane >> 4) : rowa;
                const float* pa = CTMP + rowa * 1536 + (2 * h) * 128 + d0; const float* pb = CTMP + rowb * 1536 + (2 * h) * 128 + d0;
                const f32x4 a10 = *(const f32x4*)pa, a11 = *(const f32x4*)(pa + 4), a20 = *(const f32x4*)(pa + 128), a21 = *(const f32x4*)(pa + 132);
                const f32x4 b10 = *(const f32x4*)pb, b11 = *(const f32x4*)(pb + 4), b20 = *(const f32x4*)(pb + 128), b21 = *(const f32x4*)(pb + 132);
#pragma unroll
                for (int q = 0; q < 2; ++q) { if (q == 1 && !two) break;
                    const f32x4 x0 = q ? b10 - lam * b20 : a10 - lam * a20, x1 = q ? b11 - lam * b21 : a11 - lam * a21;
                    float ss = (x0.x * x0.x + x0.y * x0.y) + (x0.z * x0.z + x0.w * x0.w) + (x1.x * x1.x + x1.y * x1.y) + (x1.z * x1.z + x1.w * x1.w);
                    ss += __shfl_xor(ss, 1); ss += __shfl_xor(ss, 2); ss += __shfl_xor(ss, 4); ss += __shfl_xor(ss, 8);
                    const float rstd = rsqrtf(ss * (1.0f / 128.0f) + EPS) * (1.0f - lam_init);
                    v4u o; o.x = pk2(x0.x * rstd * g0.x, x0.y * rstd * g0.y); o.y = pk2(x0.z * rstd * g0.z, x0.w * rstd * g0.w);
                    o.z = pk2(x1.x * rstd * g1.x, x1.y * rstd * g1.y); o.w = pk2(x1.z * rstd * g1.z, x1.w * rstd * g1.w);
                    *(v4u*)(OC + (q ? rowb : rowa) * 1536 + h * 128 + d0) = o; } }
        }
        return;
    }
    for (int it = gw; it < (CH / 4) * 8; it += NGW) { const int slot = it & 7; const size_t row = (size_t)(it >> 3) * 4 + (lane >> 4);
        if (slot < 2) { const int hg = slot;
            const float l0 = BLSE[row * 8 + hg], l1 = BLSE[row * 8 + 2 + hg], l2 = BLSE[row * 8 + 4 + hg];
            const float mx = fmaxf(l0, fmaxf(l1, l2)); float w0 = __expf(l0 - mx), w1 = __expf(l1 - mx), w2 = __expf(l2 - mx);
            const float inv = 1.0f / (w0 + w1 + w2); w0 *= inv; w1 *= inv; w2 *= inv;
            const v4u a0 = *(const v4u*)(BTMP + row * 768 + (0 + hg) * 128 + d0), a1 = *(const v4u*)(BTMP + row * 768 + (2 + hg) * 128 + d0), a2 = *(const v4u*)(BTMP + row * 768 + (4 + hg) * 128 + d0);
            v4u o;
            o.x = pk2(w0 * bflo(a0.x) + w1 * bflo(a1.x) + w2 * bflo(a2.x), w0 * bfhi(a0.x) + w1 * bfhi(a1.x) + w2 * bfhi(a2.x));
            o.y = pk2(w0 * bflo(a0.y) + w1 * bflo(a1.y) + w2 * bflo(a2.y), w0 * bfhi(a0.y) + w1 * bfhi(a1.y) + w2 * bfhi(a2.y));
            o.z = pk2(w0 * bflo(a0.z) + w1 * bflo(a1.z) + w2 * bflo(a2.z), w0 * bfhi(a0.z) + w1 * bfhi(a1.z) + w2 * bfhi(a2.z));
            o.w = pk2(w0 * bflo(a0.w) + w1 * bflo(a1.w) + w2 * bflo(a2.w), w0 * bfhi(a0.w) + w1 * bfhi(a1.w) + w2 * bfhi(a2.w));
            *(v4u*)(OB + row * 1536 + hg * 128 + d0) = o;
        } else { const int h = slot - 2;
            const float* p1 = CTMP + row * 1536 + (2 * h) * 128 + d0; const float* p2 = p1 + 128;
            const f32x4 x0 = *(const f32x4*)p1 - lam * *(const f32x4*)p2, x1 = *(const f32x4*)(p1 + 4) - lam * *(const f32x4*)(p2 + 4);
            float ss = (x0.x * x0.x + x0.y * x0.y) + (x0.z * x0.z + x0.w * x0.w) + (x1.x * x1.x + x1.y * x1.y) + (x1.z * x1.z + x1.w * x1.w);
            ss += __shfl_xor(ss, 1); ss += __shfl_xor(ss, 2); ss += __shfl_xor(ss, 4); ss += __shfl_xor(ss, 8);
            const float rstd = rsqrtf(ss * (1.0f / 128.0f) + EPS) * (1.0f - lam_init);
            const f32x4 g0 = *(const f32x4*)(subln + d0), g1 = *(const f32x4*)(subln + d0 + 4);
            v4u o; o.x = pk2(x0.x * rstd * g0.x, x0.y * rstd * g0.y); o.y = pk2(x0.z * rstd * g0.z, x0.w * rstd * g0.w);
            o.z = pk2(x1.x * rstd * g1.x, x1.y * rstd * g1.y); o.w = pk2(x1.z * rstd * g1.z, x1.w * rstd * g1.w);
            *(v4u*)(OC + row * 1536 + h * 128 + d0) = o;
        }
    }
}
#define CHECK_HOOK(stage, c, l) do {} while (0)
#define CHECK_FINAL() do {} while (0)

#ifndef PHMASK
#define PHMASK 0xFFFF
#endif
#define PH(k) ((PHMASK >> (k)) & 1)
#ifndef DUPMASK
#define DUPMASK 0
#endif
#define DUP(k) ((DUPMASK >> (k)) & 1)
#ifndef BARX
#define BARX 1
#endif
__global__ void __launch_bounds__(NWAVES * 64, 2) fwd(Args kargs) {
    extern __shared__ __attribute__((aligned(16))) unsigned char lds_raw[];
    LAS unsigned char* lds = (LAS unsigned char*)lds_raw;
    volatile LAS unsigned* MISC = (volatile LAS unsigned*)(lds + MISC_OFF);
    int tid = threadIdx.x, lane = tid & 63, wave = __builtin_amdgcn_readfirstlane(tid >> 6);
    for (int u = tid; u < (LDS_BYTES - LDSCTL_OFF) / 4; u += NWAVES * 64) ((LAS unsigned*)(lds + LDSCTL_OFF))[u] = 0u;
    __syncthreads();
    const AL a{};
    XcdBarrier bar = xcd_barrier_post((unsigned*)(a.ws() + WS_CTL) + CW_BAR, MISC + 8);
#define GRID_BAR() do { for (int b_ = 0; b_ < BARX; ++b_) xcd_barrier(bar); } while (0)
    int G = gridDim.x, bid = (int)blockIdx.x;
#define LAUNDER() do { asm volatile("" : "+s"(G), "+s"(bid)); tid = threadIdx.x; asm volatile("" : "+v"(tid)); lane = tid & 63; wave = __builtin_amdgcn_readfirstlane(tid >> 6); } while (0)
#define GW (bid * NWAVES + wave)
#define NGW_ (G * NWAVES)

    if (PH(0)) phase_modp(a, lds, tid, lane, wave);
    if (DUP(0)) { __syncthreads(); phase_modp(a, lds, tid, lane, wave); }
    GRID_BAR();
    if (PH(1)) phase_pro2(a, lds, tid, lane, wave, G);
    if (DUP(1)) { __syncthreads(); phase_pro2(a, lds, tid, lane, wave, G); }
    GRID_BAR();
    CHECK_HOOK(0, 0, 0);

#pragma unroll 1
    for (int cl = 0; cl < NCHUNK * 2; ++cl) {
        int c = cl >> 1, l = cl & 1;
        asm volatile("" : "+s"(c), "+s"(l));
#define R0 (c * CH)
#define PROMPT (R0 < 32768)
#define S_ (PROMPT ? 4096 : 2048)
#define TSH (PROMPT ? 12 : 11)
#define SEQ0 (PROMPT ? (R0 >> 12) : 8 + ((R0 - 32768) >> 11))
#define XIN0 (PROMPT ? a.in(I_XP) + (size_t)R0 * DM : a.in(I_XS) + (size_t)(R0 - 32768) * DM)
#define XO (a.out() + (size_t)R0 * DM)
#define XCUR (l == 0 ? XIN0 : (const float*)XO)
#define MODL ((const float*)(a.ws() + WS_MOD) + (size_t)l * 24 * 12288)
#define WL (a.ws() + WS_W + (size_t)l * W_LAYER)
        if (PH(2)) { LAUNDER(); phase_norm(XCUR, a.in(I_N1G) + l * DM, MODL, 0, 2048, SEQ0, TSH, (bf16*)(a.ws() + A_H), GW, NGW_, lane); }
        if (DUP(2)) { LAUNDER(); __syncthreads(); phase_norm(XCUR, a.in(I_N1G) + l * DM, MODL, 0, 2048, SEQ0, TSH, (bf16*)(a.ws() + A_H), GW, NGW_, lane); }
        GRID_BAR(); CHECK_HOOK(1, c, l);
        for (int rep_ = 0; rep_ < (PH(3) ? 1 + DUP(3) : 0); ++rep_) { LAUNDER(); unsigned char* ws = a.ws(); pg8::Gemm g{(const pg8::bf16_t*)(ws + A_H), (const pg8::bf16_t*)(WL + WO_IG), CH, 2 * INC, DM}; pg8::StaticOrder So; So.init(CH, 2 * INC, G, bid);
          pg8::EpiIn E{(pg8::bf16_t*)(ws + A_Z), (pg8::bf16_t*)(ws + A_G), a.in(I_BGATE) + l * INC};
          pg8::gemm_phase<pg8::EpiIn, pg8::StaticOrder, true, true>(lds + RING_OFF, g, So, E); }
        GRID_BAR(); CHECK_HOOK(2, c, l);
        if (PH(4)) { LAUNDER(); phase_prep(a, l, lds, S_, TSH, GW, NGW_, wave, lane); }
        if (DUP(4)) { LAUNDER(); __syncthreads(); phase_prep(a, l, lds, S_, TSH, GW, NGW_, wave, lane); }
        GRID_BAR(); CHECK_HOOK(3, c, l);
        if (PH(5)) { LAUNDER(); phase_attn(a, l, lds, S_, TSH, tid, wave, lane); }
        if (DUP(5)) { LAUNDER(); __syncthreads(); phase_attn(a, l, lds, S_, TSH, tid, wave, lane); }
        if (DUP(12) || DUP(13) || DUP(14)) { LAUNDER(); __syncthreads(); phase_attn(a, l, lds, S_, TSH, tid, wave, lane, DUP(12) | (DUP(13) << 1) | (DUP(14) << 2)); }
        GRID_BAR(); CHECK_HOOK(4, c, l);
        if (PH(6)) { LAUNDER(); phase_combine(a, l, GW, NGW_, lane); }
        if (DUP(6)) { LAUNDER(); __syncthreads(); phase_combine(a, l, GW, NGW_, lane); }
        GRID_BAR(); CHECK_HOOK(5, c, l);
        for (int rep_ = 0; rep_ < (PH(7) ? 1 + DUP(7) : 0); ++rep_) { LAUNDER(); unsigned char* ws = a.ws(); pg8::StaticOrder So; So.init(CH, DM, G, bid);
          pg8::Gemm g{(const pg8::bf16_t*)(ws + A_OA), (const pg8::bf16_t*)(WL + WO_BRA), CH, DM, 1536}; pg8::EpiBrM E{(pg8::bf16_t*)(ws + A_H), (const pg8::bf16_t*)(ws + A_G)};
          pg8::gemm_phase<pg8::EpiBrM, pg8::StaticOrder, true, true>(lds + RING_OFF, g, So, E); }
        GRID_BAR(); CHECK_HOOK(6, c, l);
        if (PH(8)) { LAUNDER(); unsigned char* ws = a.ws(); pg8::Gemm g{(const pg8::bf16_t*)(ws + A_H), (const pg8::bf16_t*)(WL + WO_OUT), CH, DM, DM}; pg8::StaticOrder So; So.init(CH, DM, G, bid);
          if (DUP(8)) { pg8::EpiRes E0{XCUR, (float*)(ws + A_G), MODL + 2 * 2048, SEQ0, TSH}; pg8::gemm_phase<pg8::EpiRes, pg8::StaticOrder, true, true>(lds + RING_OFF, g, So, E0); }
          pg8::EpiRes E{XCUR, XO, MODL + 2 * 2048, SEQ0, TSH};
          pg8::gemm_phase<pg8::EpiRes, pg8::StaticOrder, true, true>(lds + RING_OFF, g, So, E); }
        GRID_BAR(); CHECK_HOOK(7, c, l);
        if (PH(9)) { LAUNDER(); phase_norm(XO, a.in(I_N2G) + l * DM, MODL, 3 * 2048, 4 * 2048, SEQ0, TSH, (bf16*)(a.ws() + A_H), GW, NGW_, lane); }
        if (DUP(9)) { LAUNDER(); __syncthreads(); phase_norm(XO, a.in(I_N2G) + l * DM, MODL, 3 * 2048, 4 * 2048, SEQ0, TSH, (bf16*)(a.ws() + A_H), GW, NGW_, lane); }
        GRID_BAR(); CHECK_HOOK(8, c, l);
        for (int rep_ = 0; rep_ < (PH(10) ? 1 + DUP(10) : 0); ++rep_) { LAUNDER(); unsigned char* ws = a.ws(); pg8::Gemm g{(const pg8::bf16_t*)(ws + A_H), (const pg8::bf16_t*)(WL + WO_FF1), CH, DFF, DM}; pg8::StaticOrder So; So.init(CH, DFF, G, bid);
          pg8::EpiRelu2 E{(pg8::bf16_t*)(ws + A_U), DFF};
          pg8::gemm_phase<pg8::EpiRelu2, pg8::StaticOrder, true, true>(lds + RING_OFF, g, So, E); }
        GRID_BAR(); CHECK_HOOK(9, c, l);
        if (PH(11)) { LAUNDER(); unsigned char* ws = a.ws(); pg8::Gemm g{(const pg8::bf16_t*)(ws + A_U), (const pg8::bf16_t*)(WL + WO_FF2), CH, DM, DFF}; pg8::StaticOrder So; So.init(CH, DM, G, bid);
          if (DUP(11)) { pg8::EpiRes E0{XO, (float*)(ws + A_G), MODL + 5 * 2048, SEQ0, TSH}; pg8::gemm_phase<pg8::EpiRes, pg8::StaticOrder, true, true>(lds + RING_OFF, g, So, E0); }
          pg8::EpiRes E{XO, XO, MODL + 5 * 2048, SEQ0, TSH};
          pg8::gemm_phase<pg8::EpiRes, pg8::StaticOrder, true, true>(lds + RING_OFF, g, So, E); }
        GRID_BAR(); CHECK_HOOK(10, c, l);
    }
    CHECK_FINAL();
}

extern "C" void kernel_launch(void* const* d_in, const int* in_sizes, int n_in, void* d_out, int out_size, void* d_ws, size_t ws_size, hipStream_t stream) {
    static int grid = 0;
    if (grid == 0) {
        if (n_in != 29 || out_size != MTOT * DM || ws_size < WS_END) { fprintf(stderr, "kernel_launch: unexpected shapes (n_in %d out %d ws %zu need %zu)\n", n_in, out_size, ws_size, (size_t)WS_END); grid = -1; return; }
        int dev = 0, cus = 0, per_cu = 0;
        if (hipGetDevice(&dev) != hipSuccess || hipDeviceGetAttribute(&cus, hipDeviceAttributeMultiprocessorCount, dev) != hipSuccess) { grid = -1; return; }
        if (hipFuncSetAttribute((const void*)fwd, hipFuncAttributeMaxDynamicSharedMemorySize, LDS_BYTES) != hipSuccess) { grid = -1; return; }
        if (hipOccupancyMaxActiveBlocksPerMultiprocessor(&per_cu, (const void*)fwd, NWAVES * 64, LDS_BYTES) != hipSuccess || per_cu < 1) { fprintf(stderr, "kernel_launch: occupancy query says %d\n", per_cu); }
        (void)hipGetLastError();
        grid = cus;
    }
    if (grid < 0) return;
    if (hipMemsetAsync((char*)d_ws + WS_CTL, 0, CTL_ZERO_BYTES, stream) != hipSuccess) return;
    Args a{};
    for (int i = 0; i < 29; ++i) a.in[i] = (const float*)d_in[i];
    a.out = (float*)d_out; a.ws = (unsigned char*)d_ws;
    hipLaunchKernelGGL(fwd, dim3(grid), dim3(NWAVES * 64), LDS_BYTES, stream, a);
}
```

Before: 20.30 ms.

## Tile-major gate storage, bf16 residual deltas folded into norm, pipelined weight transpose

Gate activations are now written in a tile- and lane-major layout, so the branch-merge epilogue reads them with contiguous 16-byte loads instead of strided row accesses. The output-projection and FF2 epilogues no longer do the fp32 residual read-modify-write. They write a gated bf16 delta, which the next norm phase (or a new final pass) adds to the residual stream. The weight-transpose prologue is software-pipelined so the next item's global loads overlap the current item's LDS transpose and store, and one unroll factor is raised. Together this cuts epilogue memory traffic, at the cost of rounding residual deltas to bf16 and adding an extra pass at chunk and layer boundaries.

```diff
diff --git a/kernel.hip b/kernel.hip
--- a/kernel.hip
+++ b/kernel.hip
@@ -42,21 +42,31 @@
     bf16_t* Z; bf16_t* G; const float* bgate;
     __device__ __forceinline__ void operator()(const f32x4 (&acc)[2][2][4][2], const Unit& u, int wr, int wc, int fr, int fq) const {
         const int row0 = u.pm * BM + wr * 64 + fr; const bool gate = u.pn >= 24;
-        const int col0 = (gate ? u.pn - 24 : u.pn) * BM + wc * 32 + 8 * fq; bf16_t* base = gate ? G : Z;
-        f32x4 bv[2][2];
-#pragma unroll
-        for (int bj = 0; bj < 2; ++bj)
-#pragma unroll
-            for (int n = 0; n < 2; ++n) bv[bj][n] = gate ? *(const f32x4*)(bgate + col0 + bj * HALF + 4 * n) : (f32x4){0.f, 0.f, 0.f, 0.f};
-#pragma unroll
-        for (int ai = 0; ai < 2; ++ai)
-#pragma unroll
-            for (int m = 0; m < 4; ++m) { bf16_t* rowp = base + (size_t)(row0 + ai * HALF + m * 16) * 6144 + col0;
-#pragma unroll
-                for (int bj = 0; bj < 2; ++bj) { f32x4 v0 = acc[ai][bj][m][0] + bv[bj][0], v1 = acc[ai][bj][m][1] + bv[bj][1];
-                    if (gate) { v0 = (f32x4){sigm(v0[0]), sigm(v0[1]), sigm(v0[2]), sigm(v0[3])}; v1 = (f32x4){sigm(v1[0]), sigm(v1[1]), sigm(v1[2]), sigm(v1[3])}; }
-                    u32x4 w; w.x = cvt_pk_bf16(v0[0], v0[1]); w.y = cvt_pk_bf16(v0[2], v0[3]); w.z = cvt_pk_bf16(v1[0], v1[1]); w.w = cvt_pk_bf16(v1[2], v1[3]);
-                    *(u32x4*)(rowp + bj * HALF) = w; } }
+        if (!gate) { const int col0 = u.pn * BM + wc * 32 + 8 * fq;
+#pragma unroll
+            for (int ai = 0; ai < 2; ++ai)
+#pragma unroll
+                for (int m = 0; m < 4; ++m) { bf16_t* rowp = Z + (size_t)(row0 + ai * HALF + m * 16) * 6144 + col0;
+#pragma unroll
+                    for (int bj = 0; bj < 2; ++bj) { const f32x4 v0 = acc[ai][bj][m][0], v1 = acc[ai][bj][m][1];
+                        u32x4 w; w.x = cvt_pk_bf16(v0[0], v0[1]); w.y = cvt_pk_bf16(v0[2], v0[3]); w.z = cvt_pk_bf16(v1[0], v1[1]); w.w = cvt_pk_bf16(v1[2], v1[3]);
+                        *(u32x4*)(rowp + bj * HALF) = w; } }
+        } else { const int gt = u.pn - 24, col0 = gt * BM + wc * 32 + 8 * fq, lane = fq * 16 + fr, wave = wr * 4 + wc;
+            f32x4 bv[2][2];
+#pragma unroll
+            for (int bj = 0; bj < 2; ++bj)
+#pragma unroll
+                for (int n = 0; n < 2; ++n) bv[bj][n] = *(const f32x4*)(bgate + col0 + bj * HALF + 4 * n);
+            bf16_t* tp = G + (size_t)(u.pm * 24 + gt) * 65536 + (size_t)wave * 8192 + lane * 8;
+#pragma unroll
+            for (int ai = 0; ai < 2; ++ai)
+#pragma unroll
+                for (int m = 0; m < 4; ++m)
+#pragma unroll
+                    for (int bj = 0; bj < 2; ++bj) { const f32x4 v0 = acc[ai][bj][m][0] + bv[bj][0], v1 = acc[ai][bj][m][1] + bv[bj][1];
+                        u32x4 w; w.x = cvt_pk_bf16(sigm(v0[0]), sigm(v0[1])); w.y = cvt_pk_bf16(sigm(v0[2]), sigm(v0[3])); w.z = cvt_pk_bf16(sigm(v1[0]), sigm(v1[1])); w.w = cvt_pk_bf16(sigm(v1[2]), sigm(v1[3]));
+                        *(u32x4*)(tp + ((ai * 4 + m) * 2 + bj) * 512) = w; }
+        }
     }
 };
 struct EpiRelu2 {
@@ -121,40 +131,62 @@
 };
 
 struct EpiBrM {
-    static constexpr bool PERM = false, AFTER_DRAIN = false, HAS_MID = true; static constexpr int MID_T0 = 8, MID_T1 = 12;
+    static constexpr bool PERM = true, AFTER_DRAIN = false, HAS_MID = true; static constexpr int MID_T0 = 8, MID_T1 = 12;
     bf16_t* MRG; const bf16_t* Gt;
-    __device__ __forceinline__ static f32x4 ld4(const bf16_t* p) { const u32x2 w = *(const u32x2*)p;
-        return (f32x4){__uint_as_float(w.x << 16), __uint_as_float(w.x & 0xffff0000u), __uint_as_float(w.y << 16), __uint_as_float(w.y & 0xffff0000u)}; }
+    __device__ __forceinline__ static void up8(const u32x4 w, f32x4& lo, f32x4& hi) {
+        lo = (f32x4){__uint_as_float(w.x << 16), __uint_as_float(w.x & 0xffff0000u), __uint_as_float(w.y << 16), __uint_as_float(w.y & 0xffff0000u)};
+        hi = (f32x4){__uint_as_float(w.z << 16), __uint_as_float(w.z & 0xffff0000u), __uint_as_float(w.w << 16), __uint_as_float(w.w & 0xffff0000u)}; }
+    __device__ __forceinline__ static f32x4 rdiv(const f32x4 a, const f32x4 b) { return (f32x4){a[0] * __builtin_amdgcn_rcpf(b[0]), a[1] * __builtin_amdgcn_rcpf(b[1]), a[2] * __builtin_amdgcn_rcpf(b[2]), a[3] * __builtin_amdgcn_rcpf(b[3])}; }
     __device__ __forceinline__ void mid(f32x4 (&acc)[2][2][4][2], const Unit& u, int t, int wr, int wc, int fr, int fq) const {
-        int row0 = u.pm * BM + wr * 64 + fr, col0 = u.pn * BM + wc * 32 + 4 * fq; const int gprev = t == MID_T0 ? 0 : 2048;
-        asm volatile("" : "+v"(row0), "+v"(col0));
+        int off = (u.pm * 24 + u.pn + (t == MID_T0 ? 0 : 8)) * 65536 + (wr * 4 + wc) * 8192 + (fq * 16 + fr) * 8;
+        asm volatile("" : "+v"(off));
+        const bf16_t* gp = Gt + (unsigned)off;
 #pragma unroll
         for (int ai = 0; ai < 2; ++ai)
 #pragma unroll
-            for (int m = 0; m < 4; ++m) { const bf16_t* gp = Gt + (unsigned)((row0 + ai * HALF + m * 16) * 6144 + gprev + col0);
-#pragma unroll
-                for (int bj = 0; bj < 2; ++bj) {
-#pragma unroll
-                    for (int n = 0; n < 2; ++n) { const f32x4 a = ld4(gp + bj * HALF + n * 16), b = ld4(gp + 2048 + bj * HALF + n * 16);
-                        const f32x4 r = {a[0] * __builtin_amdgcn_rcpf(b[0]), a[1] * __builtin_amdgcn_rcpf(b[1]), a[2] * __builtin_amdgcn_rcpf(b[2]), a[3] * __builtin_amdgcn_rcpf(b[3])};
-                        acc[ai][bj][m][n] = acc[ai][bj][m][n] * r; }
-                    asm volatile("" ::: "memory"); } }
+            for (int m = 0; m < 4; ++m) {
+#pragma unroll
+                for (int bj = 0; bj < 2; ++bj) { const int s = ((ai * 4 + m) * 2 + bj) * 512;
+                    const u32x4 wa = *(const u32x4*)(gp + s), wb = *(const u32x4*)(gp + 8 * 65536 + s);
+                    f32x4 a0, a1, b0, b1; up8(wa, a0, a1); up8(wb, b0, b1);
+                    acc[ai][bj][m][0] = acc[ai][bj][m][0] * rdiv(a0, b0); acc[ai][bj][m][1] = acc[ai][bj][m][1] * rdiv(a1, b1); }
+                asm volatile("" ::: "memory"); }
     }
     __device__ __forceinline__ void operator()(const f32x4 (&acc)[2][2][4][2], const Unit& u, int wr, int wc, int fr, int fq) const {
-        const int row0 = u.pm * BM + wr * 64 + fr, col0 = u.pn * BM + wc * 32 + 4 * fq;
+        const int row0 = u.pm * BM + wr * 64 + fr, col0 = u.pn * BM + wc * 32 + 8 * fq;
+        const bf16_t* gp = Gt + (size_t)(u.pm * 24 + u.pn + 16) * 65536 + (wr * 4 + wc) * 8192 + (fq * 16 + fr) * 8;
 #pragma unroll
         for (int ai = 0; ai < 2; ++ai)
 #pragma unroll
-            for (int m = 0; m < 4; ++m) { const size_t row = (size_t)(row0 + ai * HALF + m * 16);
-#pragma unroll
-                for (int bj = 0; bj < 2; ++bj)
-#pragma unroll
-                    for (int n = 0; n < 2; ++n) { const int col = col0 + bj * HALF + n * 16;
-                        const f32x4 v = ld4(Gt + row * 6144 + 4096 + col) * acc[ai][bj][m][n];
-                        u32x2 w; w.x = cvt_pk_bf16(v[0], v[1]); w.y = cvt_pk_bf16(v[2], v[3]); *(u32x2*)(MRG + row * 2048 + col) = w; } }
+            for (int m = 0; m < 4; ++m) { bf16_t* rowp = MRG + (size_t)(row0 + ai * HALF + m * 16) * 2048 + col0;
+#pragma unroll
+                for (int bj = 0; bj < 2; ++bj) { const u32x4 wg = *(const u32x4*)(gp + ((ai * 4 + m) * 2 + bj) * 512); f32x4 g0, g1; up8(wg, g0, g1);
+                    const f32x4 v0 = acc[ai][bj][m][0] * g0, v1 = acc[ai][bj][m][1] * g1;
+                    u32x4 w; w.x = cvt_pk_bf16(v0[0], v0[1]); w.y = cvt_pk_bf16(v0[2], v0[3]); w.z = cvt_pk_bf16(v1[0], v1[1]); w.w = cvt_pk_bf16(v1[2], v1[3]);
+                    *(u32x4*)(rowp + bj * HALF) = w; } }
     }
 };
-
+struct EpiDelta {
+    static constexpr bool PERM = true, AFTER_DRAIN = false, HAS_MID = false; static constexpr int MID_T0 = -1, MID_T1 = -1;
+    bf16_t* Dl; const float* gbase; int seq0, tshift;
+    __device__ __forceinline__ void operator()(const f32x4 (&acc)[2][2][4][2], const Unit& u, int wr, int wc, int fr, int fq) const {
+        const int row0 = u.pm * BM + wr * 64 + fr, col0 = u.pn * BM + wc * 32 + 8 * fq;
+        const float* gp = gbase + (size_t)(seq0 + ((u.pm * BM) >> tshift)) * 12288 + col0;
+        f32x4 gv[2][2];
+#pragma unroll
+        for (int bj = 0; bj < 2; ++bj)
+#pragma unroll
+            for (int n = 0; n < 2; ++n) gv[bj][n] = *(const f32x4*)(gp + bj * HALF + 4 * n);
+#pragma unroll
+        for (int ai = 0; ai < 2; ++ai)
+#pragma unroll
+            for (int m = 0; m < 4; ++m) { bf16_t* rowp = Dl + (size_t)(row0 + ai * HALF + m * 16) * 2048 + col0;
+#pragma unroll
+                for (int bj = 0; bj < 2; ++bj) { const f32x4 v0 = acc[ai][bj][m][0] * gv[bj][0], v1 = acc[ai][bj][m][1] * gv[bj][1];
+                    u32x4 w; w.x = cvt_pk_bf16(v0[0], v0[1]); w.y = cvt_pk_bf16(v0[2], v0[3]); w.z = cvt_pk_bf16(v1[0], v1[1]); w.w = cvt_pk_bf16(v1[2], v1[3]);
+                    *(u32x4*)(rowp + bj * HALF) = w; } }
+    }
+};
 template <class Epi, class Sched, bool ALIGN_EPI = false, bool SP2 = false>
 __device__ __forceinline__ void gemm_phase(PG8_LAS unsigned char* lds, const Gemm g, const Sched& S, const Epi& E) {
     int tid_ = threadIdx.x; asm volatile("" : "+v"(tid_));
@@ -434,7 +466,7 @@
 #pragma unroll
         for (int b = 0; b < 24; ++b) { acc[b][0] = 0.f; acc[b][1] = 0.f; acc[b][2] = 0.f; }
         const float* wp = wada + ((size_t)l * 2048 + k0) * 12288 + n0;
-#pragma unroll 4
+#pragma unroll 8
         for (int kk = 0; kk < 128; ++kk) {
             const float w0 = wp[(size_t)kk * 12288], w1 = wp[(size_t)kk * 12288 + 1], w2 = wp[(size_t)kk * 12288 + 2];
 #pragma unroll
@@ -445,17 +477,21 @@
         __syncthreads();
     }
 }
-__device__ __forceinline__ void p0_transpose_item(const float* W, int K, int N, bf16* WT, int row_off, LAS float* scr, int item, int lane, int ldk = 0, int koff = 0) {
-    if (ldk == 0) ldk = K;
-    const int nblk = N / 32, kb = item / nblk, nb = item % nblk, k0 = 64 * kb, n0 = 32 * nb;
-#pragma unroll 8
-    for (int i = 0; i < 32; ++i) { const int kk = 2 * i + (lane >> 5); scr[kk * 33 + (lane & 31)] = W[(size_t)(k0 + kk) * N + n0 + (lane & 31)]; }
+struct TrItem { const float* src; bf16* dst; int N, ldk; };
+__device__ __forceinline__ void tr_load(const TrItem& t, float (&v)[32], int lane) {
+    const float* s = t.src + (size_t)(lane >> 5) * t.N + (lane & 31);
+#pragma unroll
+    for (int i = 0; i < 32; ++i) v[i] = s[(size_t)(2 * i) * t.N];
+}
+__device__ __forceinline__ void tr_store(const TrItem& t, const float (&v)[32], LAS float* scr, int lane) {
+#pragma unroll
+    for (int i = 0; i < 32; ++i) scr[(2 * i + (lane >> 5)) * 33 + (lane & 31)] = v[i];
     LDS_WAIT(); asm volatile("" ::: "memory");
     const int c = lane & 7;
 #pragma unroll
     for (int j = 0; j < 4; ++j) { const int n = (lane >> 3) + 8 * j; const LAS float* s = scr + (8 * c) * 33 + n;
         v4u o; o.x = pk2(s[0 * 33], s[1 * 33]); o.y = pk2(s[2 * 33], s[3 * 33]); o.z = pk2(s[4 * 33], s[5 * 33]); o.w = pk2(s[6 * 33], s[7 * 33]);
-        *(GAS v4u*)(WT + (size_t)(row_off + n0 + n) * ldk + koff + k0 + 8 * c) = o; }
+        *(GAS v4u*)(t.dst + (size_t)n * t.ldk + 8 * c) = o; }
     LDS_WAIT(); asm volatile("" ::: "memory");
 }
 __device__ __forceinline__ void phase_pro2(const AL& a, LAS unsigned char* lds, int tid, int lane, int wave, int G) {
@@ -483,20 +519,32 @@
     const int gw = blockIdx.x * NWAVES + wave, NGW = G * NWAVES;
     constexpr int I_IN = 32 * 192, I_BA = 8 * 64, I_BB = 4 * 64, I_BC = 12 * 64, I_OU = 32 * 64, I_F1 = 32 * 256, I_F2 = 128 * 64;
     constexpr int PER_L = 2 * I_IN + I_BA + I_BB + I_BC + I_OU + I_F1 + I_F2;
-    for (int it = gw; it < 2 * PER_L; it += NGW) {
+    auto decode = [&](int it) -> TrItem {
         const int l = it / PER_L; int r = it % PER_L; unsigned char* wl = a.ws() + WS_W + (size_t)l * W_LAYER;
-        if (r < I_IN) { p0_transpose_item(a.in(I_WIN) + (size_t)l * 2048 * 6144, 2048, 6144, (bf16*)(wl + WO_IG), 0, scr, r, lane); continue; } r -= I_IN;
-        if (r < I_IN) { p0_transpose_item(a.in(I_WGATE) + (size_t)l * 2048 * 6144, 2048, 6144, (bf16*)(wl + WO_IG), 6144, scr, r, lane); continue; } r -= I_IN;
-        if (r < I_BA) { p0_transpose_item(a.in(I_WBRA) + (size_t)l * 512 * 2048, 512, 2048, (bf16*)(wl + WO_BRA), 0, scr, r, lane, 1536, 0); continue; } r -= I_BA;
-        if (r < I_BB) { p0_transpose_item(a.in(I_WBRB) + (size_t)l * 256 * 2048, 256, 2048, (bf16*)(wl + WO_BRA), 0, scr, r, lane, 1536, 512); continue; } r -= I_BB;
-        if (r < I_BC) { p0_transpose_item(a.in(I_WBRC) + (size_t)l * 768 * 2048, 768, 2048, (bf16*)(wl + WO_BRA), 0, scr, r, lane, 1536, 768); continue; } r -= I_BC;
-        if (r < I_OU) { p0_transpose_item(a.in(I_WOUT) + (size_t)l * 2048 * 2048, 2048, 2048, (bf16*)(wl + WO_OUT), 0, scr, r, lane); continue; } r -= I_OU;
-        if (r < I_F1) { p0_transpose_item(a.in(I_WFF1) + (size_t)l * 2048 * 8192, 2048, 8192, (bf16*)(wl + WO_FF1), 0, scr, r, lane); continue; } r -= I_F1;
-        p0_transpose_item(a.in(I_WFF2) + (size_t)l * 8192 * 2048, 8192, 2048, (bf16*)(wl + WO_FF2), 0, scr, r, lane);
-    }
-}
-
-__device__ __forceinline__ void phase_norm(const float* xsrc, const float* gn, const float* modl, int sh_off, int sc_off, int seq0, int tshift, bf16* H, int gw, int NGW, int lane) {
+        const float* W; bf16* WT; int K, N, row_off = 0, ldk, koff = 0;
+        if (r < I_IN) { W = a.in(I_WIN) + (size_t)l * 2048 * 6144; K = 2048; N = 6144; WT = (bf16*)(wl + WO_IG); ldk = 2048; }
+        else if ((r -= I_IN) < I_IN) { W = a.in(I_WGATE) + (size_t)l * 2048 * 6144; K = 2048; N = 6144; WT = (bf16*)(wl + WO_IG); row_off = 6144; ldk = 2048; }
+        else if ((r -= I_IN) < I_BA) { W = a.in(I_WBRA) + (size_t)l * 512 * 2048; K = 512; N = 2048; WT = (bf16*)(wl + WO_BRA); ldk = 1536; }
+        else if ((r -= I_BA) < I_BB) { W = a.in(I_WBRB) + (size_t)l * 256 * 2048; K = 256; N = 2048; WT = (bf16*)(wl + WO_BRA); ldk = 1536; koff = 512; }
+        else if ((r -= I_BB) < I_BC) { W = a.in(I_WBRC) + (size_t)l * 768 * 2048; K = 768; N = 2048; WT = (bf16*)(wl + WO_BRA); ldk = 1536; koff = 768; }
+        else if ((r -= I_BC) < I_OU) { W = a.in(I_WOUT) + (size_t)l * 2048 * 2048; K = 2048; N = 2048; WT = (bf16*)(wl + WO_OUT); ldk = 2048; }
+        else if ((r -= I_OU) < I_F1) { W = a.in(I_WFF1) + (size_t)l * 2048 * 8192; K = 2048; N = 8192; WT = (bf16*)(wl + WO_FF1); ldk = 2048; }
+        else { r -= I_F1; W = a.in(I_WFF2) + (size_t)l * 8192 * 2048; K = 8192; N = 2048; WT = (bf16*)(wl + WO_FF2); ldk = 8192; }
+        (void)K; const int nblk = N / 32, kb = r / nblk, nb = r % nblk, k0 = 64 * kb, n0 = 32 * nb;
+        TrItem t; t.src = W + (size_t)k0 * N + n0; t.dst = WT + (size_t)(row_off + n0) * ldk + koff + k0; t.N = N; t.ldk = ldk; return t; };
+    { int it = gw; const int NIT = 2 * PER_L;
+      if (it < NIT) { TrItem cur = decode(it); float v[32]; tr_load(cur, v, lane);
+          for (;;) { const int nx = it + NGW; const bool more = nx < NIT; TrItem nt = cur; float vn[32];
+              if (more) { nt = decode(nx); tr_load(nt, vn, lane); }
+              tr_store(cur, v, scr, lane);
+              if (!more) break;
+              cur = nt; it = nx;
+#pragma unroll
+              for (int i = 0; i < 32; ++i) v[i] = vn[i]; } } }
+}
+
+template <bool HASD>
+__device__ __forceinline__ void phase_norm(const float* xsrc, const bf16* D, float* xout, const float* gn, const float* modl, int sh_off, int sc_off, int seq0, int tshift, bf16* H, int gw, int NGW, int lane) {
     for (int blk = gw; blk < CH / 8; blk += NGW) {
         const int r0 = blk * 8; const float* mo = modl + (size_t)(seq0 + (r0 >> tshift)) * 12288;
         f32x4 A[8], B[8];
@@ -506,6 +554,13 @@
             const f32x4* xr0 = (const f32x4*)(xsrc + (size_t)(r0 + r) * 2048) + lane; const f32x4* xr1 = xr0 + 512; f32x4 v0[8], v1[8]; float s0 = 0.f, s1 = 0.f;
 #pragma unroll
             for (int j = 0; j < 8; ++j) { v0[j] = xr0[64 * j]; v1[j] = xr1[64 * j]; }
+            if (HASD) { const v2u* d0 = (const v2u*)(D + (size_t)(r0 + r) * 2048) + lane; const v2u* d1 = d0 + 512; v2u e0[8], e1[8];
+#pragma unroll
+                for (int j = 0; j < 8; ++j) { e0[j] = d0[64 * j]; e1[j] = d1[64 * j]; }
+                f32x4* xo0 = (f32x4*)(xout + (size_t)(r0 + r) * 2048) + lane; f32x4* xo1 = xo0 + 512;
+#pragma unroll
+                for (int j = 0; j < 8; ++j) { v0[j] = v0[j] + (f32x4){bflo(e0[j].x), bfhi(e0[j].x), bflo(e0[j].y), bfhi(e0[j].y)}; v1[j] = v1[j] + (f32x4){bflo(e1[j].x), bfhi(e1[j].x), bflo(e1[j].y), bfhi(e1[j].y)};
+                    xo0[64 * j] = v0[j]; xo1[64 * j] = v1[j]; } }
 #pragma unroll
             for (int j = 0; j < 8; ++j) { s0 += (v0[j].x * v0[j].x + v0[j].y * v0[j].y) + (v0[j].z * v0[j].z + v0[j].w * v0[j].w); s1 += (v1[j].x * v1[j].x + v1[j].y * v1[j].y) + (v1[j].z * v1[j].z + v1[j].w * v1[j].w); }
             const float rstd0 = rsqrtf(wave_sum(s0) * (1.0f / 2048.0f) + EPS), rstd1 = rsqrtf(wave_sum(s1) * (1.0f / 2048.0f) + EPS);
@@ -515,6 +570,17 @@
 #pragma unroll
             for (int j = 0; j < 8; ++j) { const f32x4 o = v1[j] * rstd1 * A[j] + B[j]; v2u w; w.x = pk2(o.x, o.y); w.y = pk2(o.z, o.w); o8[512 + 64 * j] = w; }
         }
+    }
+}
+__device__ __forceinline__ void phase_final(const float* xsrc, const bf16* D, float* xout, int gw, int NGW, int lane) {
+    for (int r = 2 * gw; r < CH; r += 2 * NGW) {
+        const f32x4* xr0 = (const f32x4*)(xsrc + (size_t)r * 2048) + lane; const f32x4* xr1 = xr0 + 512; const v2u* d0 = (const v2u*)(D + (size_t)r * 2048) + lane; const v2u* d1 = d0 + 512;
+        f32x4 v0[8], v1[8]; v2u e0[8], e1[8];
+#pragma unroll
+        for (int j = 0; j < 8; ++j) { v0[j] = xr0[64 * j]; v1[j] = xr1[64 * j]; e0[j] = d0[64 * j]; e1[j] = d1[64 * j]; }
+        f32x4* xo0 = (f32x4*)(xout + (size_t)r * 2048) + lane; f32x4* xo1 = xo0 + 512;
+#pragma unroll
+        for (int j = 0; j < 8; ++j) { xo0[64 * j] = v0[j] + (f32x4){bflo(e0[j].x), bfhi(e0[j].x), bflo(e0[j].y), bfhi(e0[j].y)}; xo1[64 * j] = v1[j] + (f32x4){bflo(e1[j].x), bfhi(e1[j].x), bflo(e1[j].y), bfhi(e1[j].y)}; }
     }
 }
 __device__ __forceinline__ int perm_tok(int p, int dsh, int Lsh) { return dsh == 0 ? p : (((p & ((1 << Lsh) - 1)) << dsh) + (p >> Lsh)); }
@@ -939,8 +1005,10 @@
 #define XCUR (l == 0 ? XIN0 : (const float*)XO)
 #define MODL ((const float*)(a.ws() + WS_MOD) + (size_t)l * 24 * 12288)
 #define WL (a.ws() + WS_W + (size_t)l * W_LAYER)
-        if (PH(2)) { LAUNDER(); phase_norm(XCUR, a.in(I_N1G) + l * DM, MODL, 0, 2048, SEQ0, TSH, (bf16*)(a.ws() + A_H), GW, NGW_, lane); }
-        if (DUP(2)) { LAUNDER(); __syncthreads(); phase_norm(XCUR, a.in(I_N1G) + l * DM, MODL, 0, 2048, SEQ0, TSH, (bf16*)(a.ws() + A_H), GW, NGW_, lane); }
+        if (PH(2)) { LAUNDER();
+            if (l == 0) { if (c > 0) phase_final(a.out() + (size_t)(R0 - CH) * DM, (const bf16*)(a.ws() + A_VT), a.out() + (size_t)(R0 - CH) * DM, GW, NGW_, lane);
+                          phase_norm<false>(XIN0, nullptr, nullptr, a.in(I_N1G) + l * DM, MODL, 0, 2048, SEQ0, TSH, (bf16*)(a.ws() + A_H), GW, NGW_, lane); }
+            else phase_norm<true>(XO, (const bf16*)(a.ws() + A_VT), XO, a.in(I_N1G) + l * DM, MODL, 0, 2048, SEQ0, TSH, (bf16*)(a.ws() + A_H), GW, NGW_, lane); }
         GRID_BAR(); CHECK_HOOK(1, c, l);
         for (int rep_ = 0; rep_ < (PH(3) ? 1 + DUP(3) : 0); ++rep_) { LAUNDER(); unsigned char* ws = a.ws(); pg8::Gemm g{(const pg8::bf16_t*)(ws + A_H), (const pg8::bf16_t*)(WL + WO_IG), CH, 2 * INC, DM}; pg8::StaticOrder So; So.init(CH, 2 * INC, G, bid);
           pg8::EpiIn E{(pg8::bf16_t*)(ws + A_Z), (pg8::bf16_t*)(ws + A_G), a.in(I_BGATE) + l * INC};
@@ -961,23 +1029,21 @@
           pg8::gemm_phase<pg8::EpiBrM, pg8::StaticOrder, true, true>(lds + RING_OFF, g, So, E); }
         GRID_BAR(); CHECK_HOOK(6, c, l);
         if (PH(8)) { LAUNDER(); unsigned char* ws = a.ws(); pg8::Gemm g{(const pg8::bf16_t*)(ws + A_H), (const pg8::bf16_t*)(WL + WO_OUT), CH, DM, DM}; pg8::StaticOrder So; So.init(CH, DM, G, bid);
-          if (DUP(8)) { pg8::EpiRes E0{XCUR, (float*)(ws + A_G), MODL + 2 * 2048, SEQ0, TSH}; pg8::gemm_phase<pg8::EpiRes, pg8::StaticOrder, true, true>(lds + RING_OFF, g, So, E0); }
-          pg8::EpiRes E{XCUR, XO, MODL + 2 * 2048, SEQ0, TSH};
-          pg8::gemm_phase<pg8::EpiRes, pg8::StaticOrder, true, true>(lds + RING_OFF, g, So, E); }
+          pg8::EpiDelta E{(pg8::bf16_t*)(ws + A_VT), MODL + 2 * 2048, SEQ0, TSH};
+          for (int rep_ = 0; rep_ < 1 + DUP(8); ++rep_) pg8::gemm_phase<pg8::EpiDelta, pg8::StaticOrder, true, true>(lds + RING_OFF, g, So, E); }
         GRID_BAR(); CHECK_HOOK(7, c, l);
-        if (PH(9)) { LAUNDER(); phase_norm(XO, a.in(I_N2G) + l * DM, MODL, 3 * 2048, 4 * 2048, SEQ0, TSH, (bf16*)(a.ws() + A_H), GW, NGW_, lane); }
-        if (DUP(9)) { LAUNDER(); __syncthreads(); phase_norm(XO, a.in(I_N2G) + l * DM, MODL, 3 * 2048, 4 * 2048, SEQ0, TSH, (bf16*)(a.ws() + A_H), GW, NGW_, lane); }
+        if (PH(9)) { LAUNDER(); phase_norm<true>(XCUR, (const bf16*)(a.ws() + A_VT), XO, a.in(I_N2G) + l * DM, MODL, 3 * 2048, 4 * 2048, SEQ0, TSH, (bf16*)(a.ws() + A_H), GW, NGW_, lane); }
         GRID_BAR(); CHECK_HOOK(8, c, l);
         for (int rep_ = 0; rep_ < (PH(10) ? 1 + DUP(10) : 0); ++rep_) { LAUNDER(); unsigned char* ws = a.ws(); pg8::Gemm g{(const pg8::bf16_t*)(ws + A_H), (const pg8::bf16_t*)(WL + WO_FF1), CH, DFF, DM}; pg8::StaticOrder So; So.init(CH, DFF, G, bid);
           pg8::EpiRelu2 E{(pg8::bf16_t*)(ws + A_U), DFF};
           pg8::gemm_phase<pg8::EpiRelu2, pg8::StaticOrder, true, true>(lds + RING_OFF, g, So, E); }
         GRID_BAR(); CHECK_HOOK(9, c, l);
         if (PH(11)) { LAUNDER(); unsigned char* ws = a.ws(); pg8::Gemm g{(const pg8::bf16_t*)(ws + A_U), (const pg8::bf16_t*)(WL + WO_FF2), CH, DM, DFF}; pg8::StaticOrder So; So.init(CH, DM, G, bid);
-          if (DUP(11)) { pg8::EpiRes E0{XO, (float*)(ws + A_G), MODL + 5 * 2048, SEQ0, TSH}; pg8::gemm_phase<pg8::EpiRes, pg8::StaticOrder, true, true>(lds + RING_OFF, g, So, E0); }
-          pg8::EpiRes E{XO, XO, MODL + 5 * 2048, SEQ0, TSH};
-          pg8::gemm_phase<pg8::EpiRes, pg8::StaticOrder, true, true>(lds + RING_OFF, g, So, E); }
+          pg8::EpiDelta E{(pg8::bf16_t*)(ws + A_VT), MODL + 5 * 2048, SEQ0, TSH};
+          for (int rep_ = 0; rep_ < 1 + DUP(11); ++rep_) pg8::gemm_phase<pg8::EpiDelta, pg8::StaticOrder, true, true>(lds + RING_OFF, g, So, E); }
         GRID_BAR(); CHECK_HOOK(10, c, l);
     }
+    { LAUNDER(); phase_final(a.out() + (size_t)(MTOT - CH) * DM, (const bf16*)(a.ws() + A_VT), a.out() + (size_t)(MTOT - CH) * DM, GW, NGW_, lane); }
     CHECK_FINAL();
 }
 
```

New measurement: 19.73 ms. 2.8% less time.
